# Performance work log

Hardware: AMD Instinct MI355X
Metric: run time of the kernel (lower is better)

The kernel has to match this reference:

```python
import math
import jax, jax.numpy as jnp
from jax import lax
import numpy as np

D_MODEL = 1024
BATCH = 2
SEQ = 8192
DEPTH = 2

N_META = 16
DN_HEAD_DIM = 128
DN_HEADS = D_MODEL // DN_HEAD_DIM
DN_KEY_DIM = DN_HEADS * DN_HEAD_DIM
DN_VAL_DIM = DN_HEADS * DN_HEAD_DIM
QKV_DIM = 2 * DN_KEY_DIM + DN_VAL_DIM
DN_CONV = 4
CHUNK = 64
LEAD_PAD = (-N_META) % CHUNK
POOL_GROUPS = 4
POOL_WINDOWS = (2, 4, 8, 16)
POOL_GROUP_DIM = D_MODEL // 8
POOL_WIDTH = POOL_GROUPS * POOL_GROUP_DIM
POOL_OUT_GROUP = D_MODEL // POOL_GROUPS
N_BRANCHES = 2
SPLIT_SIZES = (QKV_DIM, DN_VAL_DIM, DN_HEADS, DN_HEADS, POOL_WIDTH, N_BRANCHES * D_MODEL)
IN_DIM = QKV_DIM + DN_VAL_DIM + 2 * DN_HEADS + POOL_WIDTH + N_BRANCHES * D_MODEL
D_FF = 256 * ((8 * D_MODEL // 3 + 255) // 256)
FFN_CONV = 3
NORM_EPS = 1e-6


def rms_norm(x, gain):
    xf = x.astype(jnp.float32)
    y = xf * lax.rsqrt(jnp.mean(xf * xf, axis=-1, keepdims=True) + NORM_EPS) * gain.astype(jnp.float32)
    return y.astype(x.dtype)


def l2_normalize(x):
    xf = x.astype(jnp.float32)
    return xf * lax.rsqrt(jnp.sum(xf * xf, axis=-1, keepdims=True) + NORM_EPS)


def causal_depthwise_conv(x, w):
    k_width = w.shape[0]
    length = x.shape[1]
    xp = jnp.pad(x, ((0, 0), (k_width - 1, 0), (0, 0)))
    out = xp[:, 0:length] * w[0]
    for j in range(1, k_width):
        out = out + xp[:, j:j + length] * w[j]
    return out


def chunk_gated_delta_rule(q, k, v, g, beta):
    b, t, h, dk = k.shape
    dv = v.shape[-1]
    n = t // CHUNK

    def chunks(a):
        a = a.reshape((b, n, CHUNK, h) + a.shape[3:])
        return jnp.moveaxis(a, 3, 1)

    q = chunks(q) * (dk ** -0.5)
    k = chunks(k)
    v = chunks(v)
    beta = chunks(beta)
    g = lax.cumsum(chunks(g), axis=3)
    idx = jnp.arange(CHUNK)
    causal = idx[:, None] >= idx[None, :]
    strict = idx[:, None] > idx[None, :]
    decay = jnp.exp(jnp.where(causal, g[..., :, None] - g[..., None, :], -jnp.inf))
    kb = k * beta[..., None]
    lower = jnp.where(strict, jnp.einsum('bhncd,bhnsd->bhncs', kb, k) * decay, 0.0)
    eye = jnp.eye(CHUNK, dtype=lower.dtype)
    tinv = lax.linalg.triangular_solve(lower + eye, jnp.broadcast_to(eye, lower.shape),
                                       left_side=True, lower=True, unit_diagonal=True)
    u = jnp.einsum('bhncs,bhnsv->bhncv', tinv, v * beta[..., None])
    w = jnp.einsum('bhncs,bhnsd->bhncd', tinv, kb * jnp.exp(g)[..., None])
    qk = jnp.where(causal, jnp.einsum('bhncd,bhnsd->bhncs', q, k) * decay, 0.0)
    q_dec = q * jnp.exp(g)[..., None]
    k_dec = k * jnp.exp(g[..., -1:] - g)[..., None]
    g_tot = jnp.exp(g[..., -1])

    def step(state, inp):
        q_i, k_i, u_i, w_i, qk_i, gt_i = inp
        v_new = u_i - jnp.einsum('bhck,bhkv->bhcv', w_i, state)
        o_i = jnp.einsum('bhck,bhkv->bhcv', q_i, state) + jnp.einsum('bhcs,bhsv->bhcv', qk_i, v_new)
        state = state * gt_i[..., None, None] + jnp.einsum('bhck,bhcv->bhkv', k_i, v_new)
        return state, o_i

    xs = (jnp.moveaxis(q_dec, 2, 0), jnp.moveaxis(k_dec, 2, 0), jnp.moveaxis(u, 2, 0),
          jnp.moveaxis(w, 2, 0), jnp.moveaxis(qk, 2, 0), jnp.moveaxis(g_tot, 2, 0))
    state0 = jnp.zeros((b, h, dk, dv), jnp.float32)
    _, o = lax.scan(step, state0, xs)
    o = jnp.moveaxis(o, 0, 2)
    return jnp.moveaxis(o, 1, 3).reshape(b, t, h, dv)


def multiscale_causal_pool(p, w_pool, pool_scale):
    b, l, _ = p.shape
    pg = p.astype(jnp.float32).reshape(b, l, POOL_GROUPS, POOL_GROUP_DIM)
    csum = lax.cumsum(pg, axis=1)
    pos = jnp.arange(l)
    outs = []
    for gi, win in enumerate(POOL_WINDOWS):
        c = csum[:, :, gi]
        lagged = jnp.pad(c, ((0, 0), (win, 0), (0, 0)))[:, :l]
        count = jnp.minimum(pos + 1, win).astype(jnp.float32)[None, :, None]
        outs.append((c - lagged) / count - pg[:, :, gi])
    pooled = jnp.stack(outs, axis=2)
    y = jnp.einsum('blgc,gcd->blgd', pooled, w_pool.astype(jnp.float32)).reshape(b, l, D_MODEL)
    return (y * pool_scale.astype(jnp.float32)).astype(p.dtype)


def hybrid_mixer(u, w_in, conv_qkv, a_log, dt_bias, head_norm, w_pool, pool_scale, w_out):
    b, l, _ = u.shape
    proj = jnp.einsum('bld,dp->blp', u, w_in)
    offsets = [int(o) for o in np.cumsum(SPLIT_SIZES)[:-1]]
    qkv, z, b_raw, a_raw, pool_in, gate_pre = jnp.split(proj, offsets, axis=-1)
    qkv = jax.nn.silu(causal_depthwise_conv(qkv, conv_qkv))
    q, k, v = jnp.split(qkv, [DN_KEY_DIM, 2 * DN_KEY_DIM], axis=-1)
    q = l2_normalize(q.reshape(b, l, DN_HEADS, DN_HEAD_DIM))
    k = l2_normalize(k.reshape(b, l, DN_HEADS, DN_HEAD_DIM))
    v = v.reshape(b, l, DN_HEADS, DN_HEAD_DIM).astype(jnp.float32)
    beta = jax.nn.sigmoid(b_raw.astype(jnp.float32))
    g = -jnp.exp(a_log.astype(jnp.float32)) * jax.nn.softplus(
        a_raw.astype(jnp.float32) + dt_bias.astype(jnp.float32))
    pad_r = (-(LEAD_PAD + l)) % CHUNK

    def pad_t(a):
        return jnp.pad(a, [(0, 0), (LEAD_PAD, pad_r)] + [(0, 0)] * (a.ndim - 2))

    o = chunk_gated_delta_rule(pad_t(q), pad_t(k), pad_t(v), pad_t(g), pad_t(beta))
    o = o[:, LEAD_PAD:LEAD_PAD + l]
    zf = z.astype(jnp.float32).reshape(b, l, DN_HEADS, DN_HEAD_DIM)
    o = (o * lax.rsqrt(jnp.mean(o * o, axis=-1, keepdims=True) + NORM_EPS)
         * head_norm.astype(jnp.float32) * jax.nn.silu(zf))
    y_a = o.reshape(b, l, DN_VAL_DIM).astype(u.dtype)
    y_b = multiscale_causal_pool(pool_in, w_pool, pool_scale)
    g_a, g_b = jnp.split(jax.nn.sigmoid(gate_pre), 2, axis=-1)
    y = g_a * y_a + g_b * y_b
    return jnp.einsum('bld,de->ble', y, w_out)


def conv_gated_mlp(u, w_up, conv_ffn, w_down):
    hid = jnp.einsum('bld,df->blf', u, w_up)
    hid = causal_depthwise_conv(hid, conv_ffn)
    gate, val = jnp.split(hid, 2, axis=-1)
    return jnp.einsum('blf,fd->bld', jax.nn.silu(gate) * val, w_down)


def setup_inputs(seed: int = 0) -> dict:
    key = jax.random.key(seed)
    ks = jax.random.split(key, 16)
    f32 = jnp.float32

    def normal(k, shape, scale):
        return jax.random.normal(k, shape, f32) * scale

    x = normal(ks[0], (BATCH, SEQ, D_MODEL), 1.0)
    meta_tokens = normal(ks[1], (N_META, D_MODEL), 1.0)
    norm_mix = 1.0 + normal(ks[2], (DEPTH, D_MODEL), 0.02)
    w_in = normal(ks[3], (DEPTH, D_MODEL, IN_DIM), D_MODEL ** -0.5)
    conv_qkv = normal(ks[4], (DEPTH, DN_CONV, QKV_DIM), DN_CONV ** -0.5)
    a_log = jnp.log(jax.random.uniform(ks[5], (DEPTH, DN_HEADS), f32, 1.0, 16.0))
    dt = jnp.exp(jax.random.uniform(ks[6], (DEPTH, DN_HEADS), f32, math.log(1e-3), math.log(1e-1)))
    dt_bias = dt + jnp.log(-jnp.expm1(-dt))
    head_norm = 1.0 + normal(ks[7], (DEPTH, DN_HEAD_DIM), 0.02)
    w_pool = normal(ks[8], (DEPTH, POOL_GROUPS, POOL_GROUP_DIM, POOL_OUT_GROUP), POOL_GROUP_DIM ** -0.5)
    pool_scale = 1.0 + normal(ks[9], (DEPTH, D_MODEL), 0.02)
    w_out = normal(ks[10], (DEPTH, D_MODEL, D_MODEL), D_MODEL ** -0.5)
    norm_ffn = 1.0 + normal(ks[11], (DEPTH, D_MODEL), 0.02)
    w_up = normal(ks[12], (DEPTH, D_MODEL, 2 * D_FF), D_MODEL ** -0.5)
    conv_ffn = normal(ks[13], (DEPTH, FFN_CONV, 2 * D_FF), FFN_CONV ** -0.5)
    w_down = normal(ks[14], (DEPTH, D_FF, D_MODEL), D_FF ** -0.5)
    norm_final = 1.0 + normal(ks[15], (D_MODEL,), 0.02)
    return {'x': x, 'meta_tokens': meta_tokens, 'norm_mix': norm_mix, 'w_in': w_in,
            'conv_qkv': conv_qkv, 'a_log': a_log, 'dt_bias': dt_bias, 'head_norm': head_norm,
            'w_pool': w_pool, 'pool_scale': pool_scale, 'w_out': w_out, 'norm_ffn': norm_ffn,
            'w_up': w_up, 'conv_ffn': conv_ffn, 'w_down': w_down, 'norm_final': norm_final}


def reference(x, meta_tokens, norm_mix, w_in, conv_qkv, a_log, dt_bias, head_norm, w_pool,
              pool_scale, w_out, norm_ffn, w_up, conv_ffn, w_down, norm_final):
    b = x.shape[0]
    meta = jnp.broadcast_to(meta_tokens.astype(x.dtype)[None], (b, N_META, D_MODEL))
    h = jnp.concatenate([meta, x], axis=1)
    for layer in range(DEPTH):
        h = h + hybrid_mixer(rms_norm(h, norm_mix[layer]), w_in[layer], conv_qkv[layer], a_log[layer],
                             dt_bias[layer], head_norm[layer], w_pool[layer], pool_scale[layer], w_out[layer])
        h = h + conv_gated_mlp(rms_norm(h, norm_ffn[layer]), w_up[layer], conv_ffn[layer], w_down[layer])
    h = rms_norm(h, norm_final)
    return h[:, N_META:]
```

## Files before the change

kernel.hip:

```cpp
#include <hip/hip_runtime.h>
#include <hip/hip_cooperative_groups.h>
#include <cstdio>
namespace cg = cooperative_groups;
#ifndef PROBE
#define PROBE 0
#endif
#include <hip/hip_runtime.h>
namespace pg8 {
#define PG8_LAS __attribute__((address_space(3)))
typedef unsigned short bf16_t;
typedef short bf16x8 __attribute__((ext_vector_type(8)));
typedef float f32x4 __attribute__((ext_vector_type(4)));
typedef unsigned u32x4 __attribute__((ext_vector_type(4)));
constexpr int BM = 256, BK = 64, HALF = 128, HTB = HALF * BK * 2  , STAGE_BYTES = 8 * HTB, NXCD = 8, WGM = 8;

__host__ __device__ __forceinline__ int lds_byte(int r, int c) { const int st = (r >> 4) * 2 + (c >> 5), rr = r & 15, cc = c & 31, ob = rr * 64 + cc * 2; return st * 1024 + (ob ^ (((ob >> 9) & 1) << 5)); }
__host__ __device__ __forceinline__ void stage_rc(int b, int& R, int& C) { const int st = b / 1024, sb = b % 1024, swz = sb ^ (((sb >> 9) & 1) << 5); R = (st >> 1) * 16 + swz / 64; C = (st & 1) * 32 + (swz % 64) / 2; }
__host__ __device__ __forceinline__ int perm32(int rho) { const int n = rho >> 4, i = rho & 15; return 8 * (i >> 2) + 4 * n + (i & 3); }

struct Unit { int pm, pn; };
struct Gemm { const bf16_t* A; const bf16_t* Bt; int M, N, K, lda, ldb; };

struct StaticOrder {
    int nM, nN, nwg, G, c;
    __host__ __device__ void init(int M, int N, int G_, int c_) { nM = M / BM; nN = N / BM; nwg = nM * nN; G = G_; c = c_; }
    __host__ __device__ bool next(int i, Unit& u) const {
        const long L = (long)i * G + c; if (L >= nwg) return false;
        int wgid = (int)L; { const int q = nwg / NXCD, r = nwg % NXCD, xcd = wgid % NXCD, off = wgid / NXCD; wgid = (xcd < r ? xcd * (q + 1) : r * (q + 1) + (xcd - r) * q) + off; }
        const int nig = WGM * nN, gid = wgid / nig, fm = gid * WGM, gsz = (nM - fm) < WGM ? (nM - fm) : WGM;
        u.pm = fm + ((wgid % nig) % gsz); u.pn = (wgid % nig) / gsz; return true;
    }
    __device__ __forceinline__ void a_ready(const Unit&) const {}
    __device__ __forceinline__ void done(const Unit&) const {}
};

template <class Epi, class Sched>
__device__ __forceinline__ void gemm_phase(PG8_LAS unsigned char* lds, const Gemm g, const Sched& S, const Epi& E, int tid_in) {
    int tid = tid_in; asm volatile("" : "+v"(tid)); const int wid = __builtin_amdgcn_readfirstlane(tid >> 6), lane = tid & 63, wr = wid >> 2, wc = wid & 3, fr = lane & 15, fq = lane >> 4;
    const int K = g.K, nt = K / BK;
    unsigned voffA[2], voffB[2];
#pragma unroll
    for (int i = 0; i < 2; ++i) { int R, C; stage_rc(tid * 16 + i * 8192, R, C); const int Rb = Epi::PERM ? ((R & ~31) + perm32(R & 31)) : R;
        voffA[i] = (unsigned)(R * g.lda + C) * 2u; voffB[i] = (unsigned)(Rb * g.ldb + C) * 2u; }
    const size_t kstep = (size_t)(BK * 2);
    const size_t hstepA = (size_t)HALF * g.lda * 2, hstepB = (size_t)HALF * g.ldb * 2;
    const size_t tstepA = 2 * hstepA, tstepB = 2 * hstepB;
    const unsigned ldsw = (unsigned)wid * 1024u;
    const int aoff = lds_byte(wr * 64 + fr, fq * 8), boff = lds_byte(wc * 32 + fr, fq * 8);
#define PG8_SA(b, h) (((b) * 2 + (h)) * HTB)
#define PG8_SB(b, h) ((4 + (b) * 2 + (h)) * HTB)
#define PG8_STAGE(bufoff, gbase, voff) do { _Pragma("unroll") for (int _i = 0; _i < 2; ++_i) \
        __builtin_amdgcn_global_load_lds((const unsigned*)((const char*)(gbase) + (voff)[_i]), (PG8_LAS unsigned*)(lds + (bufoff) + ldsw + _i * 8192), 16, 0, 0); } while (0)
#define PG8_LDA(dst, b, h) do { _Pragma("unroll") for (int m = 0; m < 4; ++m) _Pragma("unroll") for (int k = 0; k < 2; ++k) dst[m][k] = *(const PG8_LAS bf16x8*)(lds + PG8_SA(b, h) + aoff + m * 2048 + k * 1024); } while (0)
#define PG8_LDB(dst, b, h) do { _Pragma("unroll") for (int n = 0; n < 2; ++n) _Pragma("unroll") for (int k = 0; k < 2; ++k) dst[n][k] = *(const PG8_LAS bf16x8*)(lds + PG8_SB(b, h) + boff + n * 2048 + k * 1024); } while (0)
#define PG8_MMA(ai, bj, At, Bt) do { __builtin_amdgcn_s_setprio(1); _Pragma("unroll") for (int m = 0; m < 4; ++m) _Pragma("unroll") for (int n = 0; n < 2; ++n) _Pragma("unroll") for (int k = 0; k < 2; ++k) \
        acc[ai][bj][m][n] = __builtin_amdgcn_mfma_f32_16x16x32_bf16(Bt[n][k], At[m][k], acc[ai][bj][m][n], 0, 0, 0); __builtin_amdgcn_s_setprio(0); } while (0)
#define PG8_WAIT_V(n) asm volatile("s_waitcnt vmcnt(" #n ")" ::: "memory")
#define PG8_WAIT_L(n) asm volatile("s_waitcnt lgkmcnt(" #n ")" ::: "memory")
#define PG8_BAR __builtin_amdgcn_s_barrier()
#define PG8_SCHED __builtin_amdgcn_sched_barrier(0)
    Unit cur, nxt; int ui = 0;
    if (!S.next(0, cur)) return;
    f32x4 acc[2][2][4][2];
#pragma unroll
    for (int a = 0; a < 2; ++a)
#pragma unroll
        for (int b = 0; b < 2; ++b)
#pragma unroll
            for (int m = 0; m < 4; ++m)
#pragma unroll
                for (int n = 0; n < 2; ++n) acc[a][b][m][n] = (f32x4){0.f, 0.f, 0.f, 0.f};
    bf16x8 At[4][2], B0[2][2], B1[2][2];
    const char* cA = (const char*)g.A + (size_t)cur.pm * tstepA; const char* cB = (const char*)g.Bt + (size_t)cur.pn * tstepB;
    S.a_ready(cur);
    PG8_STAGE(PG8_SB(0, 0), cB, voffB); PG8_STAGE(PG8_SA(0, 0), cA, voffA); PG8_STAGE(PG8_SB(0, 1), cB + hstepB, voffB); PG8_STAGE(PG8_SA(0, 1), cA + hstepA, voffA);
    if (wr == 1) PG8_BAR;
    PG8_WAIT_V(4); PG8_BAR;
    PG8_STAGE(PG8_SB(1, 0), cB + kstep, voffB); PG8_STAGE(PG8_SA(1, 0), cA + kstep, voffA); PG8_STAGE(PG8_SB(1, 1), cB + hstepB + kstep, voffB);
    PG8_WAIT_V(6); PG8_BAR;
    for (;;) {
        const bool has_next = S.next(ui + 1, nxt);
        const char* nA = has_next ? (const char*)g.A + (size_t)nxt.pm * tstepA : cA; const char* nB = has_next ? (const char*)g.Bt + (size_t)nxt.pn * tstepB : cB;
        for (int t = 0; t < nt; t += 2) {
            const bool last = (t == nt - 2);
            const char* a1 = cA + (size_t)(t + 1) * kstep;
            const char* a2 = last ? nA : cA + (size_t)(t + 2) * kstep; const char* b2 = last ? nB : cB + (size_t)(t + 2) * kstep;
            const char* a3 = a2 + kstep; const char* b3 = b2 + kstep;
            if (last && has_next) S.a_ready(nxt);
            PG8_LDB(B0, 0, 0); PG8_SCHED; PG8_LDA(At, 0, 0); PG8_STAGE(PG8_SA(1, 1), a1 + hstepA, voffA);
            PG8_WAIT_L(8); PG8_BAR; PG8_WAIT_L(0); PG8_MMA(0, 0, At, B0); PG8_BAR; PG8_SCHED;
            PG8_LDB(B1, 0, 1); PG8_STAGE(PG8_SB(0, 0), b2, voffB);
            PG8_BAR; PG8_WAIT_L(0); PG8_MMA(0, 1, At, B1); PG8_BAR;
            PG8_LDA(At, 0, 1); PG8_STAGE(PG8_SA(0, 0), a2, voffA);
            PG8_BAR; PG8_WAIT_L(0); PG8_MMA(1, 0, At, B0); PG8_BAR; PG8_SCHED;
            PG8_STAGE(PG8_SB(0, 1), b2 + hstepB, voffB);
            PG8_WAIT_V(6); PG8_BAR; PG8_MMA(1, 1, At, B1); PG8_BAR;
            PG8_LDB(B0, 1, 0); PG8_SCHED; PG8_LDA(At, 1, 0); PG8_STAGE(PG8_SA(0, 1), a2 + hstepA, voffA);
            PG8_WAIT_L(8); PG8_BAR; PG8_WAIT_L(0); PG8_MMA(0, 0, At, B0); PG8_BAR; PG8_SCHED;
            PG8_LDB(B1, 1, 1); PG8_STAGE(PG8_SB(1, 0), b3, voffB);
            PG8_BAR; PG8_WAIT_L(0); PG8_MMA(0, 1, At, B1); PG8_BAR;
            PG8_LDA(At, 1, 1); PG8_STAGE(PG8_SA(1, 0), a3, voffA);
            PG8_BAR; PG8_WAIT_L(0); PG8_MMA(1, 0, At, B0); PG8_BAR; PG8_SCHED;
            PG8_STAGE(PG8_SB(1, 1), b3 + hstepB, voffB);
            PG8_WAIT_V(6); PG8_BAR; PG8_MMA(1, 1, At, B1); PG8_BAR;
        }
        if constexpr (!Epi::AFTER_DRAIN) { E(acc, cur, wr, wc, fr, fq); S.done(cur); }
        if (!has_next) break;
#pragma unroll
        for (int a = 0; a < 2; ++a)
#pragma unroll
            for (int b = 0; b < 2; ++b)
#pragma unroll
                for (int m = 0; m < 4; ++m)
#pragma unroll
                    for (int n = 0; n < 2; ++n) acc[a][b][m][n] = (f32x4){0.f, 0.f, 0.f, 0.f};
        cur = nxt; cA = nA; cB = nB; ++ui;
    }
    PG8_WAIT_V(0);
    if (wr == 0) PG8_BAR;
    PG8_BAR;
    if constexpr (Epi::AFTER_DRAIN) { E.fused(acc, cur, wr, wc, fr, fq, lds, wid, lane); S.done(cur); }
#undef PG8_SA
#undef PG8_SB
#undef PG8_STAGE
#undef PG8_LDA
#undef PG8_LDB
#undef PG8_MMA
#undef PG8_WAIT_V
#undef PG8_WAIT_L
#undef PG8_BAR
#undef PG8_SCHED
}
}


#define XB_TMO      128
#define XB_XCNT(j)  (256  + 64 * (j))
#define XB_XSUB(j)  (1280 + 64 * (j))
#define XB_XGEN(j)  (2304 + 64 * (j))
#define XB_TOP      3328
#define XB_TOPGEN   3392
#define XCD_BAR_WORDS 3456
#define XB_SPIN_CAP (1u << 18)
#define LAS __attribute__((address_space(3)))

__device__ __forceinline__ unsigned xb_ld(unsigned* p)              { return __hip_atomic_load(p, __ATOMIC_RELAXED, __HIP_MEMORY_SCOPE_AGENT); }
__device__ __forceinline__ unsigned xb_add(unsigned* p, unsigned v) { return __hip_atomic_fetch_add(p, v, __ATOMIC_RELAXED, __HIP_MEMORY_SCOPE_AGENT); }
__device__ __forceinline__ unsigned xb_xcc_id() { return (unsigned)__builtin_amdgcn_s_getreg((3 << 11) | 20) & 0xFu; }
#define XB_SPIN(cond, bar) do { unsigned _sp = 0; while (cond) { __builtin_amdgcn_s_sleep(1); \
    if ((++_sp & 255u) == 0u) { if (xb_ld(&(bar)[XB_TMO])) break; if (_sp > XB_SPIN_CAP) { atomicAdd(&(bar)[XB_TMO], 1u); break; } } } } while (0)

struct XcdBarrier { unsigned* bar; unsigned x; volatile LAS unsigned* st; };
__device__ __forceinline__ XcdBarrier xcd_barrier_post(unsigned* bar, volatile LAS unsigned* st, bool t0) {
    XcdBarrier b; b.bar = bar; b.x = xb_xcc_id(); b.st = st;
    if (t0) (void)xb_add(&bar[XB_XCNT(b.x)], 1u);
    return b;
}
__device__ __forceinline__ void xcd_barrier_complete(unsigned* bar, unsigned x, unsigned& nloc, unsigned& nx) {
    const unsigned G = gridDim.x * gridDim.y * gridDim.z;
    unsigned sum, cnt, mine, sp = 0u;
    for (;;) {
        sum = 0u; cnt = 0u; mine = 0u;
#pragma unroll
        for (unsigned j = 0; j < 16; ++j) { const unsigned c = xb_ld(&bar[XB_XCNT(j)]); sum += c; cnt += (c > 0u) ? 1u : 0u; mine = (j == x) ? c : mine; }
        if (sum == G) break;
        __builtin_amdgcn_s_sleep(1);
        if ((++sp & 255u) == 0u) { if (xb_ld(&bar[XB_TMO])) break; if (sp > XB_SPIN_CAP) { atomicAdd(&bar[XB_TMO], 1u); break; } }
    }
    nloc = mine > 0u ? mine : 1u; nx = cnt > 0u ? cnt : 1u;
}
__device__ __forceinline__ void xcd_barrier(const XcdBarrier& b, bool t0) {
    asm volatile("s_waitcnt vmcnt(0)" ::: "memory");
    __syncthreads();
    if (t0) {
        unsigned* bar = b.bar;
        __builtin_amdgcn_s_waitcnt(0);
        unsigned nloc = b.st[0], nx = b.st[1];
        if (nloc == 0u) { xcd_barrier_complete(bar, b.x, nloc, nx); b.st[0] = nloc; b.st[1] = nx; }
        const unsigned old = xb_add(&bar[XB_XSUB(b.x)], 1u);
        const unsigned gen = old / nloc;
        if (old + 1u == (gen + 1u) * nloc) {
            __builtin_amdgcn_fence(__ATOMIC_RELEASE, "agent");
            asm volatile("s_waitcnt vmcnt(0)" ::: "memory");
            const unsigned og = xb_add(&bar[XB_TOP], 1u);
            const unsigned tg = og / nx;
            if (og + 1u == (tg + 1u) * nx) xb_add(&bar[XB_TOPGEN], 1u);
            else XB_SPIN(xb_ld(&bar[XB_TOPGEN]) == tg, bar);
            __builtin_amdgcn_fence(__ATOMIC_ACQUIRE, "agent");
            xb_add(&bar[XB_XGEN(b.x)], 1u);
            asm volatile("s_waitcnt vmcnt(0)" ::: "memory");
        } else {
            XB_SPIN(xb_ld(&bar[XB_XGEN(b.x)]) == gen, bar);
            __builtin_amdgcn_fence(__ATOMIC_ACQUIRE, "agent");
            asm volatile("s_waitcnt vmcnt(0)" ::: "memory");
        }
    }
    __syncthreads();
}

using pg8::bf16_t; using pg8::bf16x8; using pg8::f32x4; using pg8::u32x4;
typedef unsigned u32x2 __attribute__((ext_vector_type(2)));
typedef __bf16 bf16x2_t __attribute__((ext_vector_type(2)));
typedef float f32x2 __attribute__((ext_vector_type(2)));
#define DI __device__ __forceinline__

constexpr int MMAIN = 16384, MPAD = 16640, IN_DIM = 6672, DFF = 2816, FF2 = 5632;
constexpr size_t SZ_ACT = (size_t)MPAD * 1024 * 2;
constexpr size_t WS_WIN = 0;
constexpr size_t WS_WOUT = WS_WIN + (size_t)6656 * 1024 * 2;
constexpr size_t WS_WUP = WS_WOUT + (size_t)1024 * 1024 * 2;
constexpr size_t WS_WDN = WS_WUP + (size_t)5632 * 1024 * 2;
constexpr size_t WS_WPT = WS_WDN + (size_t)1024 * 2816 * 2;
constexpr size_t WS_U = WS_WPT + (size_t)4 * 256 * 128 * 2;
constexpr size_t WS_QB = WS_U + SZ_ACT;
constexpr size_t WS_KB = WS_QB + SZ_ACT;
constexpr size_t WS_VB = WS_KB + SZ_ACT;
constexpr size_t WS_WB = WS_VB + SZ_ACT;
constexpr size_t WS_KTB = WS_WB + SZ_ACT;
constexpr size_t WS_QKB = WS_KTB + SZ_ACT;
constexpr size_t WS_HALO = WS_QKB + (size_t)260 * 8 * 4096 * 2;
constexpr size_t WS_BA = WS_HALO + (size_t)260 * 2 * 5632 * 2;
constexpr size_t WS_HM = WS_BA + (size_t)MPAD * 16 * 4;
constexpr size_t WS_GT = WS_HM + (size_t)256 * 1024 * 4;
constexpr size_t WS_BAR = WS_GT + (size_t)260 * 8 * 4 + 64;
constexpr size_t WS_END = WS_BAR + (size_t)XCD_BAR_WORDS * 4;
static_assert(WS_QKB + (size_t)260 * 8 * 4096 * 2 - WS_QB == (size_t)MPAD * FF2 * 2, "hid overlay");
static_assert(WS_END <= 268435456ull, "workspace");
constexpr int LDS_BYTES = 131072 + 16;

struct Params {
    const float *x, *meta, *norm_mix, *w_in, *conv_qkv, *a_log, *dt_bias, *head_norm, *w_pool, *pool_scale, *w_out, *norm_ffn, *w_up, *conv_ffn, *w_down, *norm_final;
    float* out; unsigned char* ws; int wid0, pad0;
};

DI int opaque_tid(const Params& p) { int t = (p.wid0 << 6) | (int)__builtin_amdgcn_mbcnt_hi(~0u, __builtin_amdgcn_mbcnt_lo(~0u, 0u)); asm volatile("" : "+v"(t)); return t; }
DI unsigned pk2(float a, float b) { f32x2 v = {a, b}; bf16x2_t r = __builtin_convertvector(v, bf16x2_t); return __builtin_bit_cast(unsigned, r); }
DI bf16_t f2bf(float a) { return (bf16_t)(pk2(a, 0.f) & 0xffffu); }
DI float bflo(unsigned w) { return __uint_as_float(w << 16); }
DI float bfhi(unsigned w) { return __uint_as_float(w & 0xffff0000u); }
DI float bf2f(bf16_t b) { return __uint_as_float(((unsigned)b) << 16); }
DI bf16x8 pack8(f32x4 a, f32x4 b) { u32x4 w; w.x = pk2(a[0], a[1]); w.y = pk2(a[2], a[3]); w.z = pk2(b[0], b[1]); w.w = pk2(b[2], b[3]); return __builtin_bit_cast(bf16x8, w); }
DI f32x4 mfma16(bf16x8 a, bf16x8 b, f32x4 c) { return __builtin_amdgcn_mfma_f32_16x16x32_bf16(a, b, c, 0, 0, 0); }
DI float sigm(float x) { return 1.0f / (1.0f + __expf(-x)); }
DI float silu(float x) { return x / (1.0f + __expf(-x)); }
DI float wsum(float v) { v += __shfl_xor(v, 32); v += __shfl_xor(v, 16); v += __shfl_xor(v, 8); v += __shfl_xor(v, 4); v += __shfl_xor(v, 2); v += __shfl_xor(v, 1); return v; }
DI float* hrow(const Params& p, int r) { return r < MMAIN ? p.out + (size_t)r * 1024 : (float*)(p.ws + WS_HM) + (size_t)(r - MMAIN) * 1024; }

struct EpiQKV {
    static constexpr bool PERM = true, AFTER_DRAIN = false;
    bf16_t *Q, *halo;
    DI void operator()(const f32x4 (&acc)[2][2][4][2], const pg8::Unit& u, int wr, int wc, int fr, int fq) const {
        const int which = u.pn >> 2; bf16_t* base = Q + (size_t)which * (SZ_ACT / 2);
#pragma unroll
        for (int ai = 0; ai < 2; ++ai)
#pragma unroll
            for (int m = 0; m < 4; ++m) {
                const int cb = u.pm * 4 + ai * 2 + wr, rr = m * 16 + fr;
#pragma unroll
                for (int bj = 0; bj < 2; ++bj) {
                    const int head = (u.pn & 3) * 2 + bj, cc = wc * 32 + 8 * fq;
                    const f32x4 v0 = acc[ai][bj][m][0], v1 = acc[ai][bj][m][1];
                    u32x4 w; w.x = pk2(v0[0], v0[1]); w.y = pk2(v0[2], v0[3]); w.z = pk2(v1[0], v1[1]); w.w = pk2(v1[2], v1[3]);
                    *(u32x4*)(base + ((size_t)(cb * 8 + head) * 64 + rr) * 128 + cc) = w;
                    if (m == 3 && fr >= 13) *(u32x4*)(halo + ((size_t)cb * 3 + (rr - 61)) * 3072 + u.pn * 256 + bj * 128 + cc) = w;
                }
            }
    }
};
struct EpiZPG {
    static constexpr bool PERM = true, AFTER_DRAIN = false;
    bf16_t *QB0;
    DI void operator()(const f32x4 (&acc)[2][2][4][2], const pg8::Unit& u, int wr, int wc, int fr, int fq) const {
        const int ge4 = u.pn >= 4, ge6 = u.pn >= 6, ge10 = u.pn >= 10, idx = ge4 + ge6 + ge10, is1 = (idx == 1);
        const int slot = idx + 4 * is1, ld = 1024 >> is1, c0 = (u.pn - (4 * ge4 + 2 * ge6 + 4 * ge10)) * 256;
        bf16_t* base = QB0 + (size_t)slot * (SZ_ACT / 2);
#pragma unroll
        for (int ai = 0; ai < 2; ++ai)
#pragma unroll
            for (int m = 0; m < 4; ++m) {
                const int row = u.pm * 256 + ai * 128 + wr * 64 + m * 16 + fr;
#pragma unroll
                for (int bj = 0; bj < 2; ++bj) {
                    const f32x4 v0 = acc[ai][bj][m][0], v1 = acc[ai][bj][m][1];
                    u32x4 w; w.x = pk2(v0[0], v0[1]); w.y = pk2(v0[2], v0[3]); w.z = pk2(v1[0], v1[1]); w.w = pk2(v1[2], v1[3]);
                    *(u32x4*)(base + (size_t)row * ld + c0 + bj * 128 + wc * 32 + 8 * fq) = w;
                }
            }
    }
};
struct EpiHid {
    static constexpr bool PERM = true, AFTER_DRAIN = false;
    bf16_t *H, *halo;
    DI void operator()(const f32x4 (&acc)[2][2][4][2], const pg8::Unit& u, int wr, int wc, int fr, int fq) const {
#pragma unroll
        for (int ai = 0; ai < 2; ++ai)
#pragma unroll
            for (int m = 0; m < 4; ++m) {
                const int cb = u.pm * 4 + ai * 2 + wr, rr = m * 16 + fr, row = cb * 64 + rr;
#pragma unroll
                for (int bj = 0; bj < 2; ++bj) {
                    const int col = u.pn * 256 + bj * 128 + wc * 32 + 8 * fq;
                    const f32x4 v0 = acc[ai][bj][m][0], v1 = acc[ai][bj][m][1];
                    u32x4 w; w.x = pk2(v0[0], v0[1]); w.y = pk2(v0[2], v0[3]); w.z = pk2(v1[0], v1[1]); w.w = pk2(v1[2], v1[3]);
                    *(u32x4*)(H + (size_t)row * FF2 + col) = w;
                    if (m == 3 && fr >= 14) *(u32x4*)(halo + ((size_t)cb * 2 + (rr - 62)) * FF2 + col) = w;
                }
            }
    }
};
struct EpiRes {
    static constexpr bool PERM = false, AFTER_DRAIN = false;
    float *hmain, *hmeta;
    DI void operator()(const f32x4 (&acc)[2][2][4][2], const pg8::Unit& u, int wr, int wc, int fr, int fq) const {
        const int col0 = u.pn * 256 + wc * 32 + 4 * fq;
#pragma unroll
        for (int ai = 0; ai < 2; ++ai)
#pragma unroll
            for (int m = 0; m < 4; ++m) {
                const int row = u.pm * 256 + ai * 128 + wr * 64 + m * 16 + fr;
                float* rp = (row < MMAIN ? hmain + (size_t)row * 1024 : hmeta + (size_t)(row - MMAIN) * 1024) + col0;
#pragma unroll
                for (int bj = 0; bj < 2; ++bj)
#pragma unroll
                    for (int n = 0; n < 2; ++n) { f32x4* q = (f32x4*)(rp + bj * 128 + n * 16); *q = *q + acc[ai][bj][m][n]; }
            }
    }
};

DI void cvt_tile(const float* W, int ldw, int k0, int n0src, bf16_t* Bt, int ldb, int n0dst, float* tl, int tid) {
#pragma unroll
    for (int i = 0; i < 2; ++i) { const int kk = (tid >> 4) + 32 * i, c4 = (tid & 15) * 4;
        const float4 v = *(const float4*)(W + (size_t)(k0 + kk) * ldw + n0src + c4);
        tl[kk * 65 + c4 + 0] = v.x; tl[kk * 65 + c4 + 1] = v.y; tl[kk * 65 + c4 + 2] = v.z; tl[kk * 65 + c4 + 3] = v.w; }
    __syncthreads();
    { const int nn = tid >> 3, k8 = (tid & 7) * 8; float f[8];
#pragma unroll
      for (int j = 0; j < 8; ++j) f[j] = tl[(k8 + j) * 65 + nn];
      u32x4 w; w.x = pk2(f[0], f[1]); w.y = pk2(f[2], f[3]); w.z = pk2(f[4], f[5]); w.w = pk2(f[6], f[7]);
      *(u32x4*)(Bt + (size_t)(n0dst + nn) * ldb + k0 + k8) = w; }
    __syncthreads();
}
DI void convert_weights(const Params& p, int layer, unsigned char* smem, int tid) {
    float* tl = (float*)smem;
    const float* win = p.w_in + (size_t)layer * 1024 * IN_DIM; const float* wout = p.w_out + (size_t)layer * 1024 * 1024;
    const float* wup = p.w_up + (size_t)layer * 1024 * FF2; const float* wdn = p.w_down + (size_t)layer * DFF * 1024; const float* wpl = p.w_pool + (size_t)layer * 4 * 128 * 256;
    bf16_t* Win = (bf16_t*)(p.ws + WS_WIN); bf16_t* Wout = (bf16_t*)(p.ws + WS_WOUT); bf16_t* Wup = (bf16_t*)(p.ws + WS_WUP); bf16_t* Wdn = (bf16_t*)(p.ws + WS_WDN); bf16_t* Wpt = (bf16_t*)(p.ws + WS_WPT);
    for (int t = blockIdx.x; t < 4064; t += gridDim.x) {
        if (t < 1664) { const int kt = t / 104, nt = t % 104, n0 = nt * 64; cvt_tile(win, IN_DIM, kt * 64, n0 + (n0 >= 4096 ? 16 : 0), Win, 1024, n0, tl, tid); }
        else if (t < 1920) { const int q = t - 1664; cvt_tile(wout, 1024, (q >> 4) * 64, (q & 15) * 64, Wout, 1024, (q & 15) * 64, tl, tid); }
        else if (t < 3328) { const int q = t - 1920, kt = q / 88, nt = q % 88; cvt_tile(wup, FF2, kt * 64, nt * 64, Wup, 1024, nt * 64, tl, tid); }
        else if (t < 4032) { const int q = t - 3328, kt = q >> 4, nt = q & 15; cvt_tile(wdn, 1024, kt * 64, nt * 64, Wdn, DFF, nt * 64, tl, tid); }
        else { const int q = t - 4032, g = q >> 3, kt = (q >> 2) & 1, nt = q & 3; cvt_tile(wpl + (size_t)g * 128 * 256, 256, kt * 64, nt * 64, Wpt + (size_t)g * 256 * 128, 128, nt * 64, tl, tid); }
    }
}

DI void phase_norm(const Params& p, int layer, int which, unsigned char* smem) {
    const int tid = opaque_tid(p), lane = tid & 63, wid = tid >> 6;
    float* wba = (float*)smem;
    float* BA = (float*)(p.ws + WS_BA); bf16_t* U = (bf16_t*)(p.ws + WS_U);
    if (which == 0) {
        convert_weights(p, layer, smem, tid);
        __syncthreads();
        const float* win = p.w_in + (size_t)layer * 1024 * IN_DIM;
        for (int e = tid; e < 4096; e += 512) { const int k = e >> 2, j4 = (e & 3) * 4; *(float4*)(wba + k * 20 + j4) = *(const float4*)(win + (size_t)k * IN_DIM + 4096 + j4); }
        __syncthreads();
    }
    const float* gain = (which == 0 ? p.norm_mix : p.norm_ffn) + layer * 1024;
    const bool init = (layer == 0 && which == 0);
    for (int r = blockIdx.x * 8 + wid; r < MPAD; r += gridDim.x * 8) {
        const float* src;
        if (init) { if (r < MMAIN) src = p.x + (size_t)r * 1024; else { const int rm = r - MMAIN, s = rm & 63; src = (rm < 128 && s >= 48) ? p.meta + (size_t)(s - 48) * 1024 : nullptr; } }
        else src = hrow(p, r);
        float v[16]; float ss = 0.f;
#pragma unroll
        for (int i = 0; i < 16; ++i) { v[i] = src ? src[lane + 64 * i] : 0.f; ss += v[i] * v[i]; }
        if (init) { float* hr = hrow(p, r);
#pragma unroll
            for (int i = 0; i < 16; ++i) hr[lane + 64 * i] = v[i]; }
        ss = wsum(ss);
        const float rstd = rsqrtf(ss * (1.0f / 1024.0f) + 1e-6f);
#pragma unroll
        for (int i = 0; i < 16; ++i) { v[i] = v[i] * rstd * gain[lane + 64 * i]; U[(size_t)r * 1024 + lane + 64 * i] = f2bf(v[i]); }
        if (which == 0) {
            float acc[16]; int vz = 0; asm volatile("" : "+v"(vz)); const float* wbz = wba + vz;
#pragma unroll
            for (int j = 0; j < 16; ++j) acc[j] = 0.f;
#pragma unroll
            for (int i = 0; i < 16; ++i) { const float* wr_ = wbz + (lane + 64 * i) * 20;
#pragma unroll
                for (int j4 = 0; j4 < 4; ++j4) { const float4 w = *(const float4*)(wr_ + 4 * j4);
                    acc[4 * j4 + 0] += v[i] * w.x; acc[4 * j4 + 1] += v[i] * w.y; acc[4 * j4 + 2] += v[i] * w.z; acc[4 * j4 + 3] += v[i] * w.w; } }
            float o = 0.f;
#pragma unroll
            for (int j = 0; j < 16; ++j) { const float s = wsum(acc[j]); o = (lane == j) ? s : o; }
            if (lane < 16) BA[(size_t)r * 16 + lane] = o;
        }
    }
}
DI void phase_final(const Params& p) {
    const int tid = opaque_tid(p), lane = tid & 63, wid = tid >> 6;
    for (int r = blockIdx.x * 8 + wid; r < MMAIN; r += gridDim.x * 8) {
        float* hr = p.out + (size_t)r * 1024; float v[16]; float ss = 0.f;
#pragma unroll
        for (int i = 0; i < 16; ++i) { v[i] = hr[lane + 64 * i]; ss += v[i] * v[i]; }
        ss = wsum(ss); const float rstd = rsqrtf(ss * (1.0f / 1024.0f) + 1e-6f);
#pragma unroll
        for (int i = 0; i < 16; ++i) hr[lane + 64 * i] = v[i] * rstd * p.norm_final[lane + 64 * i];
    }
}

DI void phase_p3(const Params& p, int layer, unsigned char* smem) {
    const int tid = opaque_tid(p), lane = tid & 63, wid = tid >> 6; int q4 = lane >> 4, l16 = lane & 15;
    bf16_t* qs = (bf16_t*)(smem); bf16_t* ks = (bf16_t*)(smem + 17408); bf16_t* vbT = (bf16_t*)(smem + 34816); bf16_t* kgT = (bf16_t*)(smem + 53248);
    float* Lm = (float*)(smem + 71680); bf16_t* Tb = (bf16_t*)(smem + 89088); float* sc = (float*)(smem + 98304);
    bf16_t* QB = (bf16_t*)(p.ws + WS_QB); bf16_t* KB = (bf16_t*)(p.ws + WS_KB); bf16_t* VB = (bf16_t*)(p.ws + WS_VB); bf16_t* WB = (bf16_t*)(p.ws + WS_WB);
    bf16_t* KTB = (bf16_t*)(p.ws + WS_KTB); bf16_t* QKB = (bf16_t*)(p.ws + WS_QKB); const bf16_t* HALO = (const bf16_t*)(p.ws + WS_HALO);
    const float* BA = (const float*)(p.ws + WS_BA); float* GT = (float*)(p.ws + WS_GT);
    const float* cw = p.conv_qkv + (size_t)layer * 4 * 3072;
    const float SCALE = 0.08838834764831845f;
    for (int item = blockIdx.x; item < 258 * 8; item += gridDim.x) {
        const int cb = item >> 3, h = item & 7;
        int b, c; if (cb < 256) { b = cb >> 7; c = (cb & 127) + 1; } else { b = cb - 256; c = 0; }
        const int prev_cb = (c == 0) ? -1 : (c == 1 ? 256 + b : cb - 1);
        const size_t blk = (size_t)item * 8192;
        if (wid == 0) {
            const int row = cb * 64 + lane;
            const float braw = BA[(size_t)row * 16 + h], araw = BA[(size_t)row * 16 + 8 + h];
            float beta = 1.0f / (1.0f + expf(-braw));
            const float xx = araw + p.dt_bias[layer * 8 + h]; const float sp = xx > 20.f ? xx : log1pf(expf(xx));
            float g = -expf(p.a_log[layer * 8 + h]) * sp;
            if (c == 0 && lane < 48) { g = 0.f; beta = 0.f; }
            float G = g;
#pragma unroll
            for (int off = 1; off < 64; off <<= 1) { const float t = __shfl_up(G, off); if (lane >= off) G += t; }
            const float Gl = __shfl(G, 63);
            sc[lane] = beta; sc[64 + lane] = G; sc[128 + lane] = expf(G); sc[192 + lane] = expf(Gl - G);
            if (lane == 63) GT[item] = expf(G);
        }
        __syncthreads();
        {
            const int c0 = 2 * lane, r0 = 8 * wid;
            float wq[4][2], wk[4][2], wv[4][2];
#pragma unroll
            for (int j = 0; j < 4; ++j)
#pragma unroll
                for (int e = 0; e < 2; ++e) { wq[j][e] = cw[j * 3072 + h * 128 + c0 + e]; wk[j][e] = cw[j * 3072 + 1024 + h * 128 + c0 + e]; wv[j][e] = cw[j * 3072 + 2048 + h * 128 + c0 + e]; }
            unsigned xq[11], xk[11], xv[11];
#pragma unroll
            for (int i = 0; i < 11; ++i) { const int rr = r0 - 3 + i;
                if (rr >= 0) { xq[i] = *(const unsigned*)(QB + blk + rr * 128 + c0); xk[i] = *(const unsigned*)(KB + blk + rr * 128 + c0); xv[i] = *(const unsigned*)(VB + blk + rr * 128 + c0); }
                else if (prev_cb >= 0) { const bf16_t* hp = HALO + ((size_t)prev_cb * 3 + (rr + 3)) * 3072 + h * 128 + c0; xq[i] = *(const unsigned*)hp; xk[i] = *(const unsigned*)(hp + 1024); xv[i] = *(const unsigned*)(hp + 2048); }
                else { xq[i] = 0u; xk[i] = 0u; xv[i] = 0u; } }
#pragma unroll
            for (int i = 0; i < 8; ++i) {
                const int r = r0 + i;
                float cq0 = 0.f, cq1 = 0.f, ck0 = 0.f, ck1 = 0.f, cv0 = 0.f, cv1 = 0.f;
#pragma unroll
                for (int j = 0; j < 4; ++j) { cq0 += wq[j][0] * bflo(xq[i + j]); cq1 += wq[j][1] * bfhi(xq[i + j]); ck0 += wk[j][0] * bflo(xk[i + j]); ck1 += wk[j][1] * bfhi(xk[i + j]);
                    cv0 += wv[j][0] * bflo(xv[i + j]); cv1 += wv[j][1] * bfhi(xv[i + j]); }
                cq0 = silu(cq0); cq1 = silu(cq1); ck0 = silu(ck0); ck1 = silu(ck1); cv0 = silu(cv0); cv1 = silu(cv1);
                const float sq = wsum(cq0 * cq0 + cq1 * cq1), sk = wsum(ck0 * ck0 + ck1 * ck1);
                const float rq = rsqrtf(sq + 1e-6f), rk = rsqrtf(sk + 1e-6f);
                cq0 *= rq; cq1 *= rq; ck0 *= rk; ck1 *= rk;
                const float beta = sc[r], eg = sc[128 + r];
                *(unsigned*)(qs + r * 136 + c0) = pk2(cq0, cq1); *(unsigned*)(ks + r * 136 + c0) = pk2(ck0, ck1);
                vbT[(c0 + 0) * 72 + r] = f2bf(cv0 * beta); vbT[(c0 + 1) * 72 + r] = f2bf(cv1 * beta);
                kgT[(c0 + 0) * 72 + r] = f2bf(ck0 * beta * eg); kgT[(c0 + 1) * 72 + r] = f2bf(ck1 * beta * eg);
            }
        }
        __syncthreads();
        { int lz = lane; asm volatile("" : "+v"(lz)); q4 = lz >> 4; l16 = lz & 15; }
        if (wid < 4) {
            const int mt = wid; bf16x8 a[4];
#pragma unroll
            for (int kb = 0; kb < 4; ++kb) a[kb] = *(const bf16x8*)(ks + (16 * mt + l16) * 136 + 32 * kb + 8 * q4);
            for (int nt = 0; nt <= mt; ++nt) {
                f32x4 d = {0.f, 0.f, 0.f, 0.f};
#pragma unroll
                for (int kb = 0; kb < 4; ++kb) d = mfma16(a[kb], *(const bf16x8*)(ks + (16 * nt + l16) * 136 + 32 * kb + 8 * q4), d);
                const int j_ = 16 * nt + l16; const float Gj = sc[64 + j_];
#pragma unroll
                for (int i = 0; i < 4; ++i) { const int i_ = 16 * mt + 4 * q4 + i; Lm[i_ * 68 + j_] = (i_ > j_) ? sc[i_] * d[i] * expf(sc[64 + i_] - Gj) : 0.f; }
            }
        } else {
            const int nti = wid - 4; bf16x8 bq[4]; f32x4 d[4];
#pragma unroll
            for (int kb = 0; kb < 4; ++kb) bq[kb] = *(const bf16x8*)(qs + (16 * nti + l16) * 136 + 32 * kb + 8 * q4);
            const int i_ = 16 * nti + l16; const float Gi = sc[64 + i_];
#pragma unroll
            for (int mtj = 0; mtj < 4; ++mtj) {
                f32x4 t = {0.f, 0.f, 0.f, 0.f};
                if (mtj <= nti) {
#pragma unroll
                    for (int kb = 0; kb < 4; ++kb) t = mfma16(*(const bf16x8*)(ks + (16 * mtj + l16) * 136 + 32 * kb + 8 * q4), bq[kb], t);
#pragma unroll
                    for (int i = 0; i < 4; ++i) { const int j_ = 16 * mtj + 4 * q4 + i; t[i] = (i_ >= j_) ? t[i] * SCALE * expf(Gi - sc[64 + j_]) : 0.f; }
                }
                d[mtj] = t;
            }
            *(bf16x8*)(QKB + (size_t)item * 4096 + ((nti * 2 + 0) * 64 + lane) * 8) = pack8(d[0], d[1]);
            *(bf16x8*)(QKB + (size_t)item * 4096 + ((nti * 2 + 1) * 64 + lane) * 8) = pack8(d[2], d[3]);
        }
        __syncthreads();
        if (wid == 0) {
            float t[64]; int vz; asm volatile("v_mov_b32 %0, 0" : "=v"(vz));
            const float* Lv = Lm + vz;
#pragma unroll
            for (int i = 0; i < 64; ++i) {
                float a0 = 0.f, a1 = 0.f, a2 = 0.f, a3 = 0.f;
#pragma unroll
                for (int s4 = 0; s4 < i; s4 += 4) { const float4 l = *(const float4*)(Lv + i * 68 + s4);
                    a0 += l.x * t[s4]; if (s4 + 1 < i) a1 += l.y * t[s4 + 1]; if (s4 + 2 < i) a2 += l.z * t[s4 + 2]; if (s4 + 3 < i) a3 += l.w * t[s4 + 3]; }
                t[i] = ((i == lane) ? 1.f : 0.f) - ((a0 + a1) + (a2 + a3));
                if ((i & 1) == 1) asm volatile("" ::: "memory");
            }
#pragma unroll
            for (int i = 0; i < 64; ++i) Tb[i * 72 + lane] = f2bf(t[i]);
        } else {
            { int lz = lane; asm volatile("" : "+v"(lz)); q4 = lz >> 4; l16 = lz & 15; }
            for (int f = wid - 1; f < 32; f += 7) {
                if (f < 16) {
                    const int mt = f >> 2, kb = f & 3, row = 16 * mt + l16; const float s = SCALE * sc[128 + row];
                    const u32x2 lo = *(const u32x2*)(qs + row * 136 + 32 * kb + 4 * q4), hi = *(const u32x2*)(qs + row * 136 + 32 * kb + 16 + 4 * q4);
                    u32x4 w; w.x = pk2(bflo(lo.x) * s, bfhi(lo.x) * s); w.y = pk2(bflo(lo.y) * s, bfhi(lo.y) * s); w.z = pk2(bflo(hi.x) * s, bfhi(hi.x) * s); w.w = pk2(bflo(hi.y) * s, bfhi(hi.y) * s);
                    *(u32x4*)(QB + blk + (f * 64 + lane) * 8) = w;
                } else {
                    const int ff = f - 16, mtd = ff >> 1, kb2 = ff & 1, dk = 16 * mtd + l16; float v[8];
#pragma unroll
                    for (int j = 0; j < 8; ++j) { const int tok = 32 * kb2 + 16 * (j >> 2) + 4 * q4 + (j & 3); v[j] = bf2f(ks[tok * 136 + dk]) * sc[192 + tok]; }
                    u32x4 w; w.x = pk2(v[0], v[1]); w.y = pk2(v[2], v[3]); w.z = pk2(v[4], v[5]); w.w = pk2(v[6], v[7]);
                    *(u32x4*)(KTB + blk + (ff * 64 + lane) * 8) = w;
                }
            }
        }
        __syncthreads();
        { int lz = lane; asm volatile("" : "+v"(lz)); q4 = lz >> 4; l16 = lz & 15; }
        {
            const int nt = wid; bf16x8 bv[2]; f32x4 d[4];
#pragma unroll
            for (int kb2 = 0; kb2 < 2; ++kb2) bv[kb2] = *(const bf16x8*)(vbT + (16 * nt + l16) * 72 + 32 * kb2 + 8 * q4);
#pragma unroll
            for (int mt = 0; mt < 4; ++mt) { f32x4 t = {0.f, 0.f, 0.f, 0.f};
#pragma unroll
                for (int kb2 = 0; kb2 < 2; ++kb2) t = mfma16(*(const bf16x8*)(Tb + (16 * mt + l16) * 72 + 32 * kb2 + 8 * q4), bv[kb2], t);
                d[mt] = t; }
            *(bf16x8*)(VB + blk + nt * 1024 + lane * 16) = pack8(d[0], d[1]);
            *(bf16x8*)(VB + blk + nt * 1024 + lane * 16 + 8) = pack8(d[2], d[3]);
        }
        {
            const int mtt = wid & 3, half = wid >> 2; bf16x8 bt[2]; f32x4 d[4];
#pragma unroll
            for (int kb2 = 0; kb2 < 2; ++kb2) bt[kb2] = *(const bf16x8*)(Tb + (16 * mtt + l16) * 72 + 32 * kb2 + 8 * q4);
#pragma unroll
            for (int m4 = 0; m4 < 4; ++m4) { const int mtd = 4 * half + m4; f32x4 t = {0.f, 0.f, 0.f, 0.f};
#pragma unroll
                for (int kb2 = 0; kb2 < 2; ++kb2) t = mfma16(*(const bf16x8*)(kgT + (16 * mtd + l16) * 72 + 32 * kb2 + 8 * q4), bt[kb2], t);
                d[m4] = t; }
            *(bf16x8*)(WB + blk + ((mtt * 4 + 2 * half + 0) * 64 + lane) * 8) = pack8(d[0], d[1]);
            *(bf16x8*)(WB + blk + ((mtt * 4 + 2 * half + 1) * 64 + lane) * 8) = pack8(d[2], d[3]);
        }
        __syncthreads();
    }
}

DI void scan_step(const unsigned char* buf, f32x4 (&S)[8], bf16_t* op, int lane) {
    const bf16x8* Wf = (const bf16x8*)(buf) + lane; const bf16x8* Qf = (const bf16x8*)(buf + 16384) + lane;
    const bf16x8* Kf = (const bf16x8*)(buf + 32768) + lane; const bf16x8* Pf = (const bf16x8*)(buf + 49152) + lane;
#define SC_SB() __builtin_amdgcn_sched_barrier(0)
    bf16x8 fa[16], fb[16], Sb[4], Vb[2]; f32x4 vn[4], o[4];
#pragma unroll
    for (int f = 0; f < 16; ++f) fa[f] = Wf[f * 64];
#pragma unroll
    for (int kb = 0; kb < 4; ++kb) Sb[kb] = pack8(S[2 * kb], S[2 * kb + 1]);
    SC_SB();
#pragma unroll
    for (int f = 0; f < 16; ++f) fb[f] = Qf[f * 64];
    SC_SB();
    const u32x4 u0 = *(const u32x4*)(buf + 57344 + lane * 32), u1 = *(const u32x4*)(buf + 57344 + lane * 32 + 16); const float gt = *(const float*)(buf + 57344 + 2048);
    const unsigned uw[8] = {u0.x, u0.y, u0.z, u0.w, u1.x, u1.y, u1.z, u1.w};
#pragma unroll
    for (int mt = 0; mt < 4; ++mt) { f32x4 a = {0.f, 0.f, 0.f, 0.f};
#pragma unroll
        for (int kb = 0; kb < 4; ++kb) a = mfma16(fa[mt * 4 + kb], Sb[kb], a);
        vn[mt][0] = bflo(uw[2 * mt]) - a[0]; vn[mt][1] = bfhi(uw[2 * mt]) - a[1]; vn[mt][2] = bflo(uw[2 * mt + 1]) - a[2]; vn[mt][3] = bfhi(uw[2 * mt + 1]) - a[3]; }
    SC_SB();
#pragma unroll
    for (int f = 0; f < 8; ++f) fa[f] = Pf[f * 64];
#pragma unroll
    for (int f = 0; f < 8; ++f) fa[8 + f] = Kf[f * 64];
    Vb[0] = pack8(vn[0], vn[1]); Vb[1] = pack8(vn[2], vn[3]);
    SC_SB();
#pragma unroll
    for (int mt = 0; mt < 4; ++mt) { f32x4 a = {0.f, 0.f, 0.f, 0.f};
#pragma unroll
        for (int kb = 0; kb < 4; ++kb) a = mfma16(fb[mt * 4 + kb], Sb[kb], a);
        o[mt] = a; }
    SC_SB();
#pragma unroll
    for (int f = 0; f < 8; ++f) fb[f] = Kf[(8 + f) * 64];
    SC_SB();
#pragma unroll
    for (int mt = 0; mt < 4; ++mt) { f32x4 a = o[mt];
#pragma unroll
        for (int kb2 = 0; kb2 < 2; ++kb2) a = mfma16(fa[mt * 2 + kb2], Vb[kb2], a);
        o[mt] = a; }
#pragma unroll
    for (int mtd = 0; mtd < 4; ++mtd) { f32x4 a = S[mtd] * gt;
#pragma unroll
        for (int kb2 = 0; kb2 < 2; ++kb2) a = mfma16(fa[8 + mtd * 2 + kb2], Vb[kb2], a);
        S[mtd] = a; }
    SC_SB();
#pragma unroll
    for (int mtd = 4; mtd < 8; ++mtd) { f32x4 a = S[mtd] * gt;
#pragma unroll
        for (int kb2 = 0; kb2 < 2; ++kb2) a = mfma16(fb[(mtd - 4) * 2 + kb2], Vb[kb2], a);
        S[mtd] = a; }
#pragma unroll
    for (int mt = 0; mt < 4; ++mt)
#pragma unroll
        for (int i = 0; i < 4; ++i) op[(size_t)(16 * mt + i) * 1024] = f2bf(o[mt][i]);
#undef SC_SB
}
#define SC_BAR() do { asm volatile("s_waitcnt lgkmcnt(0)" ::: "memory"); __builtin_amdgcn_s_barrier(); asm volatile("" ::: "memory"); } while (0)
DI void phase_scan(const Params& p, unsigned char* smem) {
    if (blockIdx.x >= 128) return;
    const int tid = opaque_tid(p), lane = tid & 63, wid = __builtin_amdgcn_readfirstlane(tid >> 6), q4 = lane >> 4, l16 = lane & 15;
    const int bx = blockIdx.x & 7, by = blockIdx.x >> 3, nt = by & 7, g = bx + 8 * (by >> 3), b = g >> 3, h = g & 7;
    constexpr int BUFB = 59904;
#define SC_CB(c) (((c) == 0) ? 256 + b : 128 * b + (c) - 1)
    if (wid != 0) {
        const int r = wid - 1, rr = r >> 1, slot = 3 * (rr == 0) + 4 * (rr == 2) + 5 * (rr == 3), isq = (rr == 3);
        const unsigned char* sb = p.ws + WS_QB + (size_t)slot * SZ_ACT + (size_t)(r & 1) * 8192 + lane * 16;
        const unsigned char* ub = p.ws + WS_VB + nt * 2048 + lane * 32; const float* GT = (const float*)(p.ws + WS_GT);
        const size_t istride = (size_t)16384 >> isq;
        unsigned char* d0 = smem + r * 8192 + lane * 16; unsigned char* d1 = d0 + BUFB;
        unsigned char* e0 = smem + 57344 + lane * 32; unsigned char* e1 = e0 + BUFB;
        u32x4 ra[8], rb[8], rc[8], rd[8]; u32x4 xa[2], xb[2], xc[2], xd[2]; float ga = 0.f, gb = 0.f, gc = 0.f, gd = 0.f;
#define SC_LOAD(dst, xd_, gd_, c) do { const int cc_ = (c) < 129 ? (c) : 128; const int it_ = SC_CB(cc_) * 8 + h; const unsigned char* s_ = sb + (size_t)it_ * istride; \
        _Pragma("unroll") for (int i_ = 0; i_ < 8; ++i_) dst[i_] = *(const u32x4*)(s_ + i_ * 1024); \
        if (r == 6) { const unsigned char* us_ = ub + (size_t)it_ * 16384; xd_[0] = *(const u32x4*)us_; xd_[1] = *(const u32x4*)(us_ + 16); gd_ = GT[it_]; } } while (0)
#define SC_WRITE(dptr, eptr, src, xs_, gs_) do { _Pragma("unroll") for (int i_ = 0; i_ < 8; ++i_) *(u32x4*)((dptr) + i_ * 1024) = src[i_]; \
        if (r == 6) { *(u32x4*)(eptr) = xs_[0]; *(u32x4*)((eptr) + 16) = xs_[1]; if (lane == 0) *(float*)((eptr) + 2048) = gs_; } } while (0)
        SC_LOAD(ra, xa, ga, 0); SC_WRITE(d0, e0, ra, xa, ga); SC_LOAD(ra, xa, ga, 1); SC_LOAD(rb, xb, gb, 2); SC_LOAD(rc, xc, gc, 3); SC_LOAD(rd, xd, gd, 4);
        SC_BAR();
        for (int c = 0; c < 128; c += 4) {
            SC_WRITE(d1, e1, ra, xa, ga); SC_LOAD(ra, xa, ga, c + 5); SC_BAR();
            SC_WRITE(d0, e0, rb, xb, gb); SC_LOAD(rb, xb, gb, c + 6); SC_BAR();
            SC_WRITE(d1, e1, rc, xc, gc); SC_LOAD(rc, xc, gc, c + 7); SC_BAR();
            SC_WRITE(d0, e0, rd, xd, gd); SC_LOAD(rd, xd, gd, c + 8); SC_BAR();
        }
        SC_BAR();
    } else {
        __builtin_amdgcn_s_setprio(3);
        bf16_t* OB = (bf16_t*)(p.ws + WS_KB) + (size_t)(4 * q4) * 1024 + h * 128 + 16 * nt + l16;
        f32x4 S[8];
#pragma unroll
        for (int i = 0; i < 8; ++i) S[i] = (f32x4){0.f, 0.f, 0.f, 0.f};
        SC_BAR();
        for (int c = 0; c < 128; c += 2) {
            scan_step(smem, S, OB + (size_t)(SC_CB(c) * 64) * 1024, lane); SC_BAR();
            scan_step(smem + BUFB, S, OB + (size_t)(SC_CB(c + 1) * 64) * 1024, lane); SC_BAR();
        }
        scan_step(smem, S, OB + (size_t)(SC_CB(128) * 64) * 1024, lane);
        SC_BAR();
        __builtin_amdgcn_s_setprio(0);
    }
#undef SC_LOAD
#undef SC_WRITE
#undef SC_CB
}

DI void phase_combine(const Params& p, int layer, unsigned char* smem) {
    const int tid0 = opaque_tid(p);
    bf16_t* pl = (bf16_t*)smem;
    float* rs = (float*)(smem + 66560);
    const bf16_t* OB = (const bf16_t*)(p.ws + WS_KB); const bf16_t* ZB = (const bf16_t*)(p.ws + WS_QB); const bf16_t* GA = (const bf16_t*)(p.ws + WS_VB); const bf16_t* GB = (const bf16_t*)(p.ws + WS_WB);
    const bf16_t* PB = (const bf16_t*)(p.ws + WS_QKB); bf16_t* YB = (bf16_t*)(p.ws + WS_KTB); const bf16_t* WPT = (const bf16_t*)(p.ws + WS_WPT);
    const float* hn = p.head_norm + layer * 128; const float* psc = p.pool_scale + layer * 1024;
    for (int cb = blockIdx.x; cb < 260; cb += gridDim.x) {
        int tid = tid0; asm volatile("" : "+v"(tid));
        const int lane = tid & 63, wid = tid >> 6, q4 = lane >> 4, l16 = lane & 15;
        if (cb >= 258) { const u32x4 z = {0u, 0u, 0u, 0u};
            for (int e = tid; e < 64 * 128; e += 512) *(u32x4*)(YB + (size_t)cb * 65536 + e * 8) = z;
            continue; }
        const bool meta = cb >= 256; const int b = meta ? cb - 256 : (cb >> 7);
#pragma unroll
        for (int rr = 0; rr < 8; ++rr) { const int t = 8 * wid + rr; const bf16_t* op = OB + (size_t)(cb * 64 + t) * 1024 + lane * 16;
            const u32x4 a = *(const u32x4*)op, c = *(const u32x4*)(op + 8);
            float ss = bflo(a.x) * bflo(a.x) + bfhi(a.x) * bfhi(a.x) + bflo(a.y) * bflo(a.y) + bfhi(a.y) * bfhi(a.y) + bflo(a.z) * bflo(a.z) + bfhi(a.z) * bfhi(a.z) + bflo(a.w) * bflo(a.w) + bfhi(a.w) * bfhi(a.w)
                     + bflo(c.x) * bflo(c.x) + bfhi(c.x) * bfhi(c.x) + bflo(c.y) * bflo(c.y) + bfhi(c.y) * bfhi(c.y) + bflo(c.z) * bflo(c.z) + bfhi(c.z) * bfhi(c.z) + bflo(c.w) * bflo(c.w) + bfhi(c.w) * bfhi(c.w);
            ss += __shfl_xor(ss, 1); ss += __shfl_xor(ss, 2); ss += __shfl_xor(ss, 4);
            if ((lane & 7) == 0) rs[t * 8 + (lane >> 3)] = rsqrtf(ss * (1.0f / 128.0f) + 1e-6f); }
        { const int t = tid >> 3, row0 = cb * 64 + t, pt = t - 48;
#pragma unroll
          for (int it = 0; it < 8; ++it) { const int g = it & 3, c8 = (tid & 7) + 8 * (it >> 2), win = 2 << g;
            int row = row0; asm volatile("" : "+v"(row));
            const int im = row - 8192 * b;
            u32x4 v[16];
#pragma unroll
            for (int d = 0; d < 16; ++d) if (d < win) {
                const bool ok = meta ? (d <= pt) : true; int pr; if (meta || im - d >= 0) pr = row - d; else pr = MMAIN + 64 * b + 64 + (im - d);
                v[d] = ok ? *(const u32x4*)(PB + (size_t)pr * 512 + g * 128 + c8 * 8) : (u32x4){0u, 0u, 0u, 0u}; }
            float acc[8];
#pragma unroll
            for (int j = 0; j < 8; ++j) acc[j] = 0.f;
#pragma unroll
            for (int d = 0; d < 16; ++d) if (d < win) { acc[0] += bflo(v[d].x); acc[1] += bfhi(v[d].x); acc[2] += bflo(v[d].y); acc[3] += bfhi(v[d].y); acc[4] += bflo(v[d].z); acc[5] += bfhi(v[d].z); acc[6] += bflo(v[d].w); acc[7] += bfhi(v[d].w); }
            int cnt = win; if (meta) { cnt = pt + 1 < win ? pt + 1 : win; if (cnt < 1) cnt = 1; }
            const float inv = 1.0f / (float)cnt; u32x4 w;
            w.x = pk2(acc[0] * inv - bflo(v[0].x), acc[1] * inv - bfhi(v[0].x)); w.y = pk2(acc[2] * inv - bflo(v[0].y), acc[3] * inv - bfhi(v[0].y));
            w.z = pk2(acc[4] * inv - bflo(v[0].z), acc[5] * inv - bfhi(v[0].z)); w.w = pk2(acc[6] * inv - bflo(v[0].w), acc[7] * inv - bfhi(v[0].w));
            *(u32x4*)(pl + t * 520 + g * 128 + c8 * 8) = w; asm volatile("" ::: "memory"); } }
        __syncthreads();
        { const int g = wid >> 1, colbase = 128 * wid; const bf16_t* wp = WPT + (size_t)g * 256 * 128 + (size_t)(colbase & 255) * 128;
#pragma unroll 1
          for (int j = 0; j < 4; ++j) { bf16x8 a0[4], a1[4];
              const int ca = 32 * j + 8 * (l16 >> 2) + (l16 & 3);
#pragma unroll
              for (int kb = 0; kb < 4; ++kb) { a0[kb] = *(const bf16x8*)(wp + ca * 128 + 32 * kb + 8 * q4); a1[kb] = *(const bf16x8*)(wp + (ca + 4) * 128 + 32 * kb + 8 * q4); }
              const int c0 = colbase + 32 * j + 8 * q4;
              const f32x4 hn0 = *(const f32x4*)(hn + (c0 & 127)), hn1 = *(const f32x4*)(hn + (c0 & 127) + 4), ps0 = *(const f32x4*)(psc + c0), ps1 = *(const f32x4*)(psc + c0 + 4);
              u32x4 o4[4], z4[4], a4[4], b4[4];
#pragma unroll
              for (int ntt = 0; ntt < 4; ++ntt) { const int t = 16 * ntt + l16; const size_t off = (size_t)(cb * 64 + t) * 1024 + c0;
                  if (!(meta && t < 48)) { o4[ntt] = *(const u32x4*)(OB + off); z4[ntt] = *(const u32x4*)(ZB + off); a4[ntt] = *(const u32x4*)(GA + off); b4[ntt] = *(const u32x4*)(GB + off); }
                  else { o4[ntt] = (u32x4){0u, 0u, 0u, 0u}; z4[ntt] = o4[ntt]; a4[ntt] = o4[ntt]; b4[ntt] = o4[ntt]; } }
#pragma unroll
              for (int ntt = 0; ntt < 4; ++ntt) { f32x4 d0 = {0.f, 0.f, 0.f, 0.f}, d1 = {0.f, 0.f, 0.f, 0.f};
#pragma unroll
                  for (int kb = 0; kb < 4; ++kb) { const bf16x8 bb = *(const bf16x8*)(pl + (16 * ntt + l16) * 520 + g * 128 + 32 * kb + 8 * q4); d0 = mfma16(a0[kb], bb, d0); d1 = mfma16(a1[kb], bb, d1); }
                  const int t = 16 * ntt + l16; const size_t off = (size_t)(cb * 64 + t) * 1024 + c0; u32x4 yo = {0u, 0u, 0u, 0u};
                  if (!(meta && t < 48)) {
                      const float rq = rs[t * 8 + wid];
                      const unsigned ow[4] = {o4[ntt].x, o4[ntt].y, o4[ntt].z, o4[ntt].w}, zw[4] = {z4[ntt].x, z4[ntt].y, z4[ntt].z, z4[ntt].w};
                      const unsigned aw[4] = {a4[ntt].x, a4[ntt].y, a4[ntt].z, a4[ntt].w}, bw[4] = {b4[ntt].x, b4[ntt].y, b4[ntt].z, b4[ntt].w};
                      float y[8];
#pragma unroll
                      for (int e = 0; e < 8; ++e) { const float ov = (e & 1) ? bfhi(ow[e >> 1]) : bflo(ow[e >> 1]), zv = (e & 1) ? bfhi(zw[e >> 1]) : bflo(zw[e >> 1]);
                          const float av = (e & 1) ? bfhi(aw[e >> 1]) : bflo(aw[e >> 1]), bv = (e & 1) ? bfhi(bw[e >> 1]) : bflo(bw[e >> 1]);
                          const float hv = e < 4 ? hn0[e & 3] : hn1[e & 3], pv = e < 4 ? ps0[e & 3] : ps1[e & 3], dv = e < 4 ? d0[e & 3] : d1[e & 3];
                          y[e] = sigm(av) * (ov * rq * hv * silu(zv)) + sigm(bv) * (dv * pv); }
                      yo.x = pk2(y[0], y[1]); yo.y = pk2(y[2], y[3]); yo.z = pk2(y[4], y[5]); yo.w = pk2(y[6], y[7]); }
                  *(u32x4*)(YB + off) = yo; } } }
        __syncthreads();
    }
}

DI void phase_convact(const Params& p, int layer) {
    const int tid = opaque_tid(p);
    bf16_t* HID = (bf16_t*)(p.ws + WS_QB); const bf16_t* HALO = (const bf16_t*)(p.ws + WS_HALO);
    const float* cw = p.conv_ffn + (size_t)layer * 3 * FF2;
    if (tid >= 352) return;
    const int j0 = tid * 8;
    float wg[3][8], wv[3][8];
#pragma unroll
    for (int j = 0; j < 3; ++j)
#pragma unroll
        for (int e = 0; e < 8; ++e) { wg[j][e] = cw[j * FF2 + j0 + e]; wv[j][e] = cw[j * FF2 + DFF + j0 + e]; }
    for (int cb = blockIdx.x; cb < 258; cb += gridDim.x) {
        const bool meta = cb >= 256; const int prev = meta ? -1 : ((cb & 127) == 0 ? 256 + (cb >> 7) : cb - 1);
        float g1[8], g2[8], v1[8], v2[8];
        if (prev >= 0) { const bf16_t* hp = HALO + (size_t)prev * 2 * FF2;
            const u32x4 a = *(const u32x4*)(hp + j0), c = *(const u32x4*)(hp + DFF + j0), a1 = *(const u32x4*)(hp + FF2 + j0), c1 = *(const u32x4*)(hp + FF2 + DFF + j0);
            g2[0] = bflo(a.x); g2[1] = bfhi(a.x); g2[2] = bflo(a.y); g2[3] = bfhi(a.y); g2[4] = bflo(a.z); g2[5] = bfhi(a.z); g2[6] = bflo(a.w); g2[7] = bfhi(a.w);
            v2[0] = bflo(c.x); v2[1] = bfhi(c.x); v2[2] = bflo(c.y); v2[3] = bfhi(c.y); v2[4] = bflo(c.z); v2[5] = bfhi(c.z); v2[6] = bflo(c.w); v2[7] = bfhi(c.w);
            g1[0] = bflo(a1.x); g1[1] = bfhi(a1.x); g1[2] = bflo(a1.y); g1[3] = bfhi(a1.y); g1[4] = bflo(a1.z); g1[5] = bfhi(a1.z); g1[6] = bflo(a1.w); g1[7] = bfhi(a1.w);
            v1[0] = bflo(c1.x); v1[1] = bfhi(c1.x); v1[2] = bflo(c1.y); v1[3] = bfhi(c1.y); v1[4] = bflo(c1.z); v1[5] = bfhi(c1.z); v1[6] = bflo(c1.w); v1[7] = bfhi(c1.w);
        } else {
#pragma unroll
            for (int e = 0; e < 8; ++e) { g1[e] = 0.f; g2[e] = 0.f; v1[e] = 0.f; v2[e] = 0.f; } }
        for (int tb = meta ? 48 : 0; tb < 64; tb += 8) {
            u32x4 rg[8], rv[8];
#pragma unroll
            for (int i = 0; i < 8; ++i) { const bf16_t* hp = HID + (size_t)(cb * 64 + tb + i) * FF2 + j0; rg[i] = *(const u32x4*)hp; rv[i] = *(const u32x4*)(hp + DFF); }
#pragma unroll
            for (int i = 0; i < 8; ++i) {
                const float g0[8] = {bflo(rg[i].x), bfhi(rg[i].x), bflo(rg[i].y), bfhi(rg[i].y), bflo(rg[i].z), bfhi(rg[i].z), bflo(rg[i].w), bfhi(rg[i].w)};
                const float v0[8] = {bflo(rv[i].x), bfhi(rv[i].x), bflo(rv[i].y), bfhi(rv[i].y), bflo(rv[i].z), bfhi(rv[i].z), bflo(rv[i].w), bfhi(rv[i].w)};
                float a[8];
#pragma unroll
                for (int e = 0; e < 8; ++e) { const float cg = wg[0][e] * g2[e] + wg[1][e] * g1[e] + wg[2][e] * g0[e], cv = wv[0][e] * v2[e] + wv[1][e] * v1[e] + wv[2][e] * v0[e];
                    a[e] = silu(cg) * cv; g2[e] = g1[e]; g1[e] = g0[e]; v2[e] = v1[e]; v1[e] = v0[e]; }
                u32x4 w; w.x = pk2(a[0], a[1]); w.y = pk2(a[2], a[3]); w.z = pk2(a[4], a[5]); w.w = pk2(a[6], a[7]);
                *(u32x4*)(HID + (size_t)(cb * 64 + tb + i) * FF2 + j0) = w;
            }
        }
    }
}

__global__ void __launch_bounds__(512, 2) mega_fwd(Params p0) {
    extern __shared__ __attribute__((aligned(16))) unsigned char smem[];
    cg::grid_group grid = cg::this_grid();
    PG8_LAS unsigned char* lds = (PG8_LAS unsigned char*)smem;
    const int G = (int)gridDim.x, c = (int)blockIdx.x;
    Params p = p0; p.wid0 = __builtin_amdgcn_readfirstlane((int)threadIdx.x >> 6);
    const bool t0 = (threadIdx.x == 0);
    volatile LAS unsigned* xst = (volatile LAS unsigned*)(lds + 131072);
    if (threadIdx.x < 4) xst[threadIdx.x] = 0u;
    __syncthreads();
    const XcdBarrier xbar = xcd_barrier_post((unsigned*)(p0.ws + WS_BAR), xst, t0);
    bool first_seam = true;
#define GSYNC() do { if (first_seam) { grid.sync(); first_seam = false; } else xcd_barrier(xbar, (p.wid0 == 0) && (__builtin_amdgcn_mbcnt_hi(~0u, __builtin_amdgcn_mbcnt_lo(~0u, 0u)) == 0u)); } while (0)
#define FRESH() do { size_t z_ = 0; asm volatile("" : "+s"(z_)); p.ws = p0.ws + z_; p.out = p0.out + z_; } while (0)
#define WSP(off) ((bf16_t*)(p.ws + (off)))
#pragma unroll 1
    for (int layer = 0; layer < 2; ++layer) {
        FRESH(); phase_norm(p, layer, 0, smem); GSYNC();
#if PROBE == 6
        FRESH(); phase_norm(p, layer, 0, smem); GSYNC();
#endif
        FRESH();
        { pg8::Gemm g{WSP(WS_U), WSP(WS_WIN), MPAD, 3072, 1024, 1024, 1024}; pg8::StaticOrder S; S.init(MPAD, 3072, G, c); EpiQKV E{WSP(WS_QB), WSP(WS_HALO)}; pg8::gemm_phase<EpiQKV, pg8::StaticOrder>(lds, g, S, E, opaque_tid(p)); }
        GSYNC();
        FRESH(); phase_p3(p, layer, smem); GSYNC();
#if PROBE == 2
        FRESH();
        { pg8::Gemm g{WSP(WS_U), WSP(WS_WIN), MPAD, 3072, 1024, 1024, 1024}; pg8::StaticOrder S; S.init(MPAD, 3072, G, c); EpiQKV E{WSP(WS_QB), WSP(WS_HALO)}; pg8::gemm_phase<EpiQKV, pg8::StaticOrder>(lds, g, S, E, opaque_tid(p)); }
        GSYNC();
        FRESH(); phase_p3(p, layer, smem); GSYNC();
#endif
        FRESH(); phase_scan(p, smem); GSYNC();
#if PROBE == 3
        FRESH(); phase_scan(p, smem); GSYNC();
#endif
        FRESH();
        { pg8::Gemm g{WSP(WS_U), WSP(WS_WIN) + (size_t)3072 * 1024, MPAD, 3584, 1024, 1024, 1024}; pg8::StaticOrder S; S.init(MPAD, 3584, G, c); EpiZPG E{WSP(WS_QB)}; pg8::gemm_phase<EpiZPG, pg8::StaticOrder>(lds, g, S, E, opaque_tid(p)); }
        GSYNC();
        FRESH(); phase_combine(p, layer, smem); GSYNC();
#if PROBE == 4
        FRESH(); phase_combine(p, layer, smem); GSYNC();
#endif
        FRESH();
        { pg8::Gemm g{WSP(WS_KTB), WSP(WS_WOUT), MPAD, 1024, 1024, 1024, 1024}; pg8::StaticOrder S; S.init(MPAD, 1024, G, c); EpiRes E{p.out, (float*)(p.ws + WS_HM)}; pg8::gemm_phase<EpiRes, pg8::StaticOrder>(lds, g, S, E, opaque_tid(p)); }
        GSYNC();
        FRESH(); phase_norm(p, layer, 1, smem); GSYNC();
        FRESH();
        { pg8::Gemm g{WSP(WS_U), WSP(WS_WUP), MPAD, FF2, 1024, 1024, 1024}; pg8::StaticOrder S; S.init(MPAD, FF2, G, c); EpiHid E{WSP(WS_QB), WSP(WS_HALO)}; pg8::gemm_phase<EpiHid, pg8::StaticOrder>(lds, g, S, E, opaque_tid(p)); }
        GSYNC();
#if PROBE == 7
        FRESH();
        { pg8::Gemm g{WSP(WS_U), WSP(WS_WUP), MPAD, FF2, 1024, 1024, 1024}; pg8::StaticOrder S; S.init(MPAD, FF2, G, c); EpiHid E{WSP(WS_QB), WSP(WS_HALO)}; pg8::gemm_phase<EpiHid, pg8::StaticOrder>(lds, g, S, E, opaque_tid(p)); }
        GSYNC();
#endif
        FRESH(); phase_convact(p, layer); GSYNC();
#if PROBE == 5
        FRESH();
        { pg8::Gemm g{WSP(WS_U), WSP(WS_WUP), MPAD, FF2, 1024, 1024, 1024}; pg8::StaticOrder S; S.init(MPAD, FF2, G, c); EpiHid E{WSP(WS_QB), WSP(WS_HALO)}; pg8::gemm_phase<EpiHid, pg8::StaticOrder>(lds, g, S, E, opaque_tid(p)); }
        GSYNC();
        FRESH(); phase_convact(p, layer); GSYNC();
#endif
        FRESH();
        { pg8::Gemm g{WSP(WS_QB), WSP(WS_WDN), MPAD, 1024, DFF, FF2, DFF}; pg8::StaticOrder S; S.init(MPAD, 1024, G, c); EpiRes E{p.out, (float*)(p.ws + WS_HM)}; pg8::gemm_phase<EpiRes, pg8::StaticOrder>(lds, g, S, E, opaque_tid(p)); }
        GSYNC();
    }
#if PROBE == 8
    for (int i = 0; i < 20; ++i) GSYNC();
#endif
    FRESH(); phase_final(p);
#undef FRESH
#undef WSP
#undef GSYNC
}

extern "C" void kernel_launch(void* const* d_in, const int* in_sizes, int n_in, void* d_out, int out_size, void* d_ws, size_t ws_size, hipStream_t stream) {
    static int grid_blocks = 0;
    if (!grid_blocks) {
        int dev = 0, cus = 0, per_cu = 0;
        hipGetDevice(&dev);
        hipDeviceGetAttribute(&cus, hipDeviceAttributeMultiprocessorCount, dev);
        if (hipFuncSetAttribute((const void*)mega_fwd, hipFuncAttributeMaxDynamicSharedMemorySize, LDS_BYTES) != hipSuccess) fprintf(stderr, "hipFuncSetAttribute failed\n");
        hipOccupancyMaxActiveBlocksPerMultiprocessor(&per_cu, (const void*)mega_fwd, 512, LDS_BYTES);
        if (per_cu < 1) { fprintf(stderr, "occupancy query reports %d blocks/CU\n", per_cu); per_cu = 1; }
        if (per_cu > 1) per_cu = 1;
        grid_blocks = cus * per_cu;
        if (ws_size < WS_END) fprintf(stderr, "workspace too small: %zu < %zu\n", ws_size, (size_t)WS_END);
    }
    Params p{};
    p.x = (const float*)d_in[0]; p.meta = (const float*)d_in[1]; p.norm_mix = (const float*)d_in[2]; p.w_in = (const float*)d_in[3]; p.conv_qkv = (const float*)d_in[4];
    p.a_log = (const float*)d_in[5]; p.dt_bias = (const float*)d_in[6]; p.head_norm = (const float*)d_in[7]; p.w_pool = (const float*)d_in[8]; p.pool_scale = (const float*)d_in[9];
    p.w_out = (const float*)d_in[10]; p.norm_ffn = (const float*)d_in[11]; p.w_up = (const float*)d_in[12]; p.conv_ffn = (const float*)d_in[13]; p.w_down = (const float*)d_in[14]; p.norm_final = (const float*)d_in[15];
    p.out = (float*)d_out; p.ws = (unsigned char*)d_ws;
    (void)hipMemsetAsync((unsigned char*)d_ws + WS_BAR, 0, (size_t)XCD_BAR_WORDS * 4, stream);
    void* args[] = {&p};
    hipError_t e = hipLaunchCooperativeKernel((const void*)mega_fwd, dim3(grid_blocks), dim3(512), args, LDS_BYTES, stream);
    if (e != hipSuccess) fprintf(stderr, "cooperative launch failed: %s (grid %d)\n", hipGetErrorString(e), grid_blocks);
}
```

Before: 2.668 ms.

## Split meta-token rows into small dedicated GEMM and pipeline several phases

The GEMMs now cover only the main sequence rows (MMAIN instead of MPAD). The padded meta-token rows go through a separate small MFMA meta_gemm with split-K and custom stores, so the padded 256-row tile is no longer computed. Weight conversion now software-prefetches the next tile, the norm phase prefetches the next row, and the conv path in the scan is restructured so that halo and row loads are issued before the barrier and reductions are batched across rows. Smaller edits use the rcp intrinsic in sigmoid/silu, replace the first-seam flag with an unconditional grid.sync, and add probe variants.

```diff
diff --git a/kernel.hip b/kernel.hip
--- a/kernel.hip
+++ b/kernel.hip
@@ -233,7 +233,8 @@
     float* out; unsigned char* ws; int wid0, pad0;
 };
 
-DI int opaque_tid(const Params& p) { int t = (p.wid0 << 6) | (int)__builtin_amdgcn_mbcnt_hi(~0u, __builtin_amdgcn_mbcnt_lo(~0u, 0u)); asm volatile("" : "+v"(t)); return t; }
+DI int lane_id_fresh() { int l; asm volatile("v_mbcnt_lo_u32_b32 %0, -1, 0\n\tv_mbcnt_hi_u32_b32 %0, -1, %0" : "=&v"(l)); return l; }
+DI int opaque_tid(const Params& p) { return (p.wid0 << 6) | lane_id_fresh(); }
 DI unsigned pk2(float a, float b) { f32x2 v = {a, b}; bf16x2_t r = __builtin_convertvector(v, bf16x2_t); return __builtin_bit_cast(unsigned, r); }
 DI bf16_t f2bf(float a) { return (bf16_t)(pk2(a, 0.f) & 0xffffu); }
 DI float bflo(unsigned w) { return __uint_as_float(w << 16); }
@@ -241,8 +242,8 @@
 DI float bf2f(bf16_t b) { return __uint_as_float(((unsigned)b) << 16); }
 DI bf16x8 pack8(f32x4 a, f32x4 b) { u32x4 w; w.x = pk2(a[0], a[1]); w.y = pk2(a[2], a[3]); w.z = pk2(b[0], b[1]); w.w = pk2(b[2], b[3]); return __builtin_bit_cast(bf16x8, w); }
 DI f32x4 mfma16(bf16x8 a, bf16x8 b, f32x4 c) { return __builtin_amdgcn_mfma_f32_16x16x32_bf16(a, b, c, 0, 0, 0); }
-DI float sigm(float x) { return 1.0f / (1.0f + __expf(-x)); }
-DI float silu(float x) { return x / (1.0f + __expf(-x)); }
+DI float sigm(float x) { return __builtin_amdgcn_rcpf(1.0f + __expf(-x)); }
+DI float silu(float x) { return x * __builtin_amdgcn_rcpf(1.0f + __expf(-x)); }
 DI float wsum(float v) { v += __shfl_xor(v, 32); v += __shfl_xor(v, 16); v += __shfl_xor(v, 8); v += __shfl_xor(v, 4); v += __shfl_xor(v, 2); v += __shfl_xor(v, 1); return v; }
 DI float* hrow(const Params& p, int r) { return r < MMAIN ? p.out + (size_t)r * 1024 : (float*)(p.ws + WS_HM) + (size_t)(r - MMAIN) * 1024; }
 
@@ -310,7 +311,7 @@
 };
 struct EpiRes {
     static constexpr bool PERM = false, AFTER_DRAIN = false;
-    float *hmain, *hmeta;
+    float *hmain, *hmeta; float scale;
     DI void operator()(const f32x4 (&acc)[2][2][4][2], const pg8::Unit& u, int wr, int wc, int fr, int fq) const {
         const int col0 = u.pn * 256 + wc * 32 + 4 * fq;
 #pragma unroll
@@ -322,44 +323,94 @@
 #pragma unroll
                 for (int bj = 0; bj < 2; ++bj)
 #pragma unroll
-                    for (int n = 0; n < 2; ++n) { f32x4* q = (f32x4*)(rp + bj * 128 + n * 16); *q = *q + acc[ai][bj][m][n]; }
+                    for (int n = 0; n < 2; ++n) { f32x4* q = (f32x4*)(rp + bj * 128 + n * 16); *q = *q + acc[ai][bj][m][n] * scale; }
             }
     }
 };
 
-DI void cvt_tile(const float* W, int ldw, int k0, int n0src, bf16_t* Bt, int ldb, int n0dst, float* tl, int tid) {
-#pragma unroll
-    for (int i = 0; i < 2; ++i) { const int kk = (tid >> 4) + 32 * i, c4 = (tid & 15) * 4;
-        const float4 v = *(const float4*)(W + (size_t)(k0 + kk) * ldw + n0src + c4);
-        tl[kk * 65 + c4 + 0] = v.x; tl[kk * 65 + c4 + 1] = v.y; tl[kk * 65 + c4 + 2] = v.z; tl[kk * 65 + c4 + 3] = v.w; }
-    __syncthreads();
-    { const int nn = tid >> 3, k8 = (tid & 7) * 8; float f[8];
-#pragma unroll
-      for (int j = 0; j < 8; ++j) f[j] = tl[(k8 + j) * 65 + nn];
-      u32x4 w; w.x = pk2(f[0], f[1]); w.y = pk2(f[2], f[3]); w.z = pk2(f[4], f[5]); w.w = pk2(f[6], f[7]);
-      *(u32x4*)(Bt + (size_t)(n0dst + nn) * ldb + k0 + k8) = w; }
-    __syncthreads();
-}
-DI void convert_weights(const Params& p, int layer, unsigned char* smem, int tid) {
-    float* tl = (float*)smem;
+struct MstQKV { bf16_t *Q, *halo; DI void operator()(int b, int i, int col, float v) const {
+    const int which = col >> 10, head = (col >> 7) & 7, cc = col & 127, cb = 256 + b, rr = 48 + i; const bf16_t w = f2bf(v);
+    Q[(size_t)which * (SZ_ACT / 2) + ((size_t)(cb * 8 + head) * 64 + rr) * 128 + cc] = w;
+    if (rr >= 61) halo[((size_t)cb * 3 + rr - 61) * 3072 + col] = w; } };
+struct MstZPG { bf16_t* QB0; DI void operator()(int b, int i, int col, float v) const {
+    const int ge1 = col >= 1024, ge2 = col >= 1536, ge3 = col >= 2560, idx = ge1 + ge2 + ge3, is1 = (idx == 1);
+    const int slot = idx + 4 * is1, ld = 1024 >> is1, c = col - (1024 * ge1 + 512 * ge2 + 1024 * ge3); const size_t row = MMAIN + 64 * b + 48 + i;
+    QB0[(size_t)slot * (SZ_ACT / 2) + row * ld + c] = f2bf(v); } };
+struct MstRes { float* hm; DI void operator()(int b, int i, int col, float v) const { hm[(size_t)(64 * b + 48 + i) * 1024 + col] += v; } };
+struct MstHid { bf16_t *H, *halo; DI void operator()(int b, int i, int col, float v) const {
+    const size_t row = MMAIN + 64 * b + 48 + i; const int rr = 48 + i; const bf16_t w = f2bf(v);
+    H[row * FF2 + col] = w; if (rr >= 62) halo[((size_t)(256 + b) * 2 + rr - 62) * FF2 + col] = w; } };
+template <class St> DI void meta_gemm(unsigned char* smem, const bf16_t* A, int lda, const bf16_t* Bt, int ldb, int K, int nitems, const St& st, int tid) {
+    const int lane = tid & 63, wid = tid >> 6, q4 = lane >> 4, l16 = lane & 15, nt = wid & 3, kh = wid >> 2;
+    float* red = (float*)smem + (nt * 64 + lane) * 8;
+    for (int it = (int)gridDim.x - 1 - (int)blockIdx.x; it < nitems; it += gridDim.x) {
+        const int n0 = it * 64 + 16 * nt;
+        const bf16_t* a0 = A + (size_t)(MMAIN + 48 + l16) * lda + 8 * q4; const bf16_t* a1 = a0 + (size_t)64 * lda;
+        const bf16_t* bp = Bt + (size_t)(n0 + l16) * ldb + 8 * q4;
+        const int kbeg = kh * (K / 2), kend = kbeg + K / 2;
+        f32x4 d0 = {0.f, 0.f, 0.f, 0.f}, d1 = {0.f, 0.f, 0.f, 0.f};
+        for (int k = kbeg; k < kend; k += 128) { bf16x8 fa0[4], fa1[4], fb[4];
+#pragma unroll
+            for (int s = 0; s < 4; ++s) { fa0[s] = *(const bf16x8*)(a0 + k + 32 * s); fa1[s] = *(const bf16x8*)(a1 + k + 32 * s); fb[s] = *(const bf16x8*)(bp + k + 32 * s); }
+#pragma unroll
+            for (int s = 0; s < 4; ++s) { d0 = mfma16(fa0[s], fb[s], d0); d1 = mfma16(fa1[s], fb[s], d1); } }
+        if (kh == 1) { *(f32x4*)red = d0; *(f32x4*)(red + 4) = d1; }
+        __syncthreads();
+        if (kh == 0) { d0 += *(const f32x4*)red; d1 += *(const f32x4*)(red + 4);
+#pragma unroll
+            for (int e = 0; e < 4; ++e) { st(0, 4 * q4 + e, n0 + l16, d0[e]); st(1, 4 * q4 + e, n0 + l16, d1[e]); } }
+        __syncthreads();
+    }
+}
+
+struct CvtTile { const float* src; bf16_t* dst; int ldw, ldb; };
+DI CvtTile cvt_decode(const Params& p, int layer, int t) {
     const float* win = p.w_in + (size_t)layer * 1024 * IN_DIM; const float* wout = p.w_out + (size_t)layer * 1024 * 1024;
     const float* wup = p.w_up + (size_t)layer * 1024 * FF2; const float* wdn = p.w_down + (size_t)layer * DFF * 1024; const float* wpl = p.w_pool + (size_t)layer * 4 * 128 * 256;
     bf16_t* Win = (bf16_t*)(p.ws + WS_WIN); bf16_t* Wout = (bf16_t*)(p.ws + WS_WOUT); bf16_t* Wup = (bf16_t*)(p.ws + WS_WUP); bf16_t* Wdn = (bf16_t*)(p.ws + WS_WDN); bf16_t* Wpt = (bf16_t*)(p.ws + WS_WPT);
-    for (int t = blockIdx.x; t < 4064; t += gridDim.x) {
-        if (t < 1664) { const int kt = t / 104, nt = t % 104, n0 = nt * 64; cvt_tile(win, IN_DIM, kt * 64, n0 + (n0 >= 4096 ? 16 : 0), Win, 1024, n0, tl, tid); }
-        else if (t < 1920) { const int q = t - 1664; cvt_tile(wout, 1024, (q >> 4) * 64, (q & 15) * 64, Wout, 1024, (q & 15) * 64, tl, tid); }
-        else if (t < 3328) { const int q = t - 1920, kt = q / 88, nt = q % 88; cvt_tile(wup, FF2, kt * 64, nt * 64, Wup, 1024, nt * 64, tl, tid); }
-        else if (t < 4032) { const int q = t - 3328, kt = q >> 4, nt = q & 15; cvt_tile(wdn, 1024, kt * 64, nt * 64, Wdn, DFF, nt * 64, tl, tid); }
-        else { const int q = t - 4032, g = q >> 3, kt = (q >> 2) & 1, nt = q & 3; cvt_tile(wpl + (size_t)g * 128 * 256, 256, kt * 64, nt * 64, Wpt + (size_t)g * 256 * 128, 128, nt * 64, tl, tid); }
-    }
-}
-
+    CvtTile c;
+    if (t < 1664) { const int kt = t / 104, nt = t % 104, n0 = nt * 64; c.src = win + (size_t)(kt * 64) * IN_DIM + n0 + (n0 >= 4096 ? 16 : 0); c.ldw = IN_DIM; c.dst = Win + (size_t)n0 * 1024 + kt * 64; c.ldb = 1024; }
+    else if (t < 1920) { const int q = t - 1664, kt = q >> 4, nt = q & 15; c.src = wout + (size_t)(kt * 64) * 1024 + nt * 64; c.ldw = 1024; c.dst = Wout + (size_t)(nt * 64) * 1024 + kt * 64; c.ldb = 1024; }
+    else if (t < 3328) { const int q = t - 1920, kt = q / 88, nt = q % 88; c.src = wup + (size_t)(kt * 64) * FF2 + nt * 64; c.ldw = FF2; c.dst = Wup + (size_t)(nt * 64) * 1024 + kt * 64; c.ldb = 1024; }
+    else if (t < 4032) { const int q = t - 3328, kt = q >> 4, nt = q & 15; c.src = wdn + (size_t)(kt * 64) * 1024 + nt * 64; c.ldw = 1024; c.dst = Wdn + (size_t)(nt * 64) * DFF + kt * 64; c.ldb = DFF; }
+    else { const int q = t - 4032, g = q >> 3, kt = (q >> 2) & 1, nt = q & 3; c.src = wpl + (size_t)g * 128 * 256 + (size_t)(kt * 64) * 256 + nt * 64; c.ldw = 256; c.dst = Wpt + (size_t)g * 256 * 128 + (size_t)(nt * 64) * 128 + kt * 64; c.ldb = 128; }
+    return c;
+}
+DI void convert_weights(const Params& p, int layer, unsigned char* smem, int tid, int t_begin, int t_end, int blk, int nblk) {
+    float* tl = (float*)smem;
+    const int kk = tid >> 4, c4 = (tid & 15) * 4, nn = tid >> 3, k8 = (tid & 7) * 8;
+    int t = t_begin + blk; if (t >= t_end) return;
+    CvtTile cur = cvt_decode(p, layer, t);
+    float4 v0 = *(const float4*)(cur.src + (size_t)kk * cur.ldw + c4), v1 = *(const float4*)(cur.src + (size_t)(kk + 32) * cur.ldw + c4);
+    for (;;) {
+        const int tn = t + nblk; const bool more = tn < t_end;
+        CvtTile nxt = cur; float4 n0 = v0, n1 = v1;
+        if (more) { nxt = cvt_decode(p, layer, tn); n0 = *(const float4*)(nxt.src + (size_t)kk * nxt.ldw + c4); n1 = *(const float4*)(nxt.src + (size_t)(kk + 32) * nxt.ldw + c4); }
+        tl[kk * 65 + c4 + 0] = v0.x; tl[kk * 65 + c4 + 1] = v0.y; tl[kk * 65 + c4 + 2] = v0.z; tl[kk * 65 + c4 + 3] = v0.w;
+        tl[(kk + 32) * 65 + c4 + 0] = v1.x; tl[(kk + 32) * 65 + c4 + 1] = v1.y; tl[(kk + 32) * 65 + c4 + 2] = v1.z; tl[(kk + 32) * 65 + c4 + 3] = v1.w;
+        __syncthreads();
+        { float f[8];
+#pragma unroll
+          for (int j = 0; j < 8; ++j) f[j] = tl[(k8 + j) * 65 + nn];
+          u32x4 w; w.x = pk2(f[0], f[1]); w.y = pk2(f[2], f[3]); w.z = pk2(f[4], f[5]); w.w = pk2(f[6], f[7]);
+          *(u32x4*)(cur.dst + (size_t)nn * cur.ldb + k8) = w; }
+        __syncthreads();
+        if (!more) break;
+        t = tn; cur = nxt; v0 = n0; v1 = n1;
+    }
+}
+
+DI const float* norm_src(const Params& p, bool init, int r) {
+    if (!init) return hrow(p, r);
+    if (r < MMAIN) return p.x + (size_t)r * 1024;
+    const int rm = r - MMAIN, s = rm & 63; return (rm < 128 && s >= 48) ? p.meta + (size_t)(s - 48) * 1024 : nullptr;
+}
 DI void phase_norm(const Params& p, int layer, int which, unsigned char* smem) {
     const int tid = opaque_tid(p), lane = tid & 63, wid = tid >> 6;
     float* wba = (float*)smem;
     float* BA = (float*)(p.ws + WS_BA); bf16_t* U = (bf16_t*)(p.ws + WS_U);
     if (which == 0) {
-        convert_weights(p, layer, smem, tid);
+        convert_weights(p, layer, smem, tid, 0, 1664, (int)blockIdx.x, (int)gridDim.x);
         __syncthreads();
         const float* win = p.w_in + (size_t)layer * 1024 * IN_DIM;
         for (int e = tid; e < 4096; e += 512) { const int k = e >> 2, j4 = (e & 3) * 4; *(float4*)(wba + k * 20 + j4) = *(const float4*)(win + (size_t)k * IN_DIM + 4096 + j4); }
@@ -367,13 +418,18 @@
     }
     const float* gain = (which == 0 ? p.norm_mix : p.norm_ffn) + layer * 1024;
     const bool init = (layer == 0 && which == 0);
-    for (int r = blockIdx.x * 8 + wid; r < MPAD; r += gridDim.x * 8) {
-        const float* src;
-        if (init) { if (r < MMAIN) src = p.x + (size_t)r * 1024; else { const int rm = r - MMAIN, s = rm & 63; src = (rm < 128 && s >= 48) ? p.meta + (size_t)(s - 48) * 1024 : nullptr; } }
-        else src = hrow(p, r);
+    int r = blockIdx.x * 8 + wid; const int rstep = gridDim.x * 8;
+    float nv[16];
+    { const float* s0 = r < MPAD ? norm_src(p, init, r) : nullptr;
+#pragma unroll
+      for (int i = 0; i < 16; ++i) nv[i] = s0 ? s0[lane + 64 * i] : 0.f; }
+    for (; r < MPAD; r += rstep) {
         float v[16]; float ss = 0.f;
 #pragma unroll
-        for (int i = 0; i < 16; ++i) { v[i] = src ? src[lane + 64 * i] : 0.f; ss += v[i] * v[i]; }
+        for (int i = 0; i < 16; ++i) { v[i] = nv[i]; ss += v[i] * v[i]; }
+        { const int rn = r + rstep; const float* s1 = rn < MPAD ? norm_src(p, init, rn) : nullptr;
+#pragma unroll
+          for (int i = 0; i < 16; ++i) nv[i] = s1 ? s1[lane + 64 * i] : 0.f; }
         if (init) { float* hr = hrow(p, r);
 #pragma unroll
             for (int i = 0; i < 16; ++i) hr[lane + 64 * i] = v[i]; }
@@ -423,6 +479,19 @@
         int b, c; if (cb < 256) { b = cb >> 7; c = (cb & 127) + 1; } else { b = cb - 256; c = 0; }
         const int prev_cb = (c == 0) ? -1 : (c == 1 ? 256 + b : cb - 1);
         const size_t blk = (size_t)item * 8192;
+            const int c0 = 2 * lane, r0 = 8 * wid;
+            float wq[4][2], wk[4][2], wv[4][2];
+#pragma unroll
+            for (int j = 0; j < 4; ++j)
+#pragma unroll
+                for (int e = 0; e < 2; ++e) { wq[j][e] = cw[j * 3072 + h * 128 + c0 + e]; wk[j][e] = cw[j * 3072 + 1024 + h * 128 + c0 + e]; wv[j][e] = cw[j * 3072 + 2048 + h * 128 + c0 + e]; }
+            unsigned xq[11], xk[11], xv[11];
+#pragma unroll
+            for (int i = 0; i < 11; ++i) { const int rr = r0 - 3 + i;
+                if (c == 0 && rr < 48) { xq[i] = 0u; xk[i] = 0u; xv[i] = 0u; }
+                else if (rr >= 0) { xq[i] = *(const unsigned*)(QB + blk + rr * 128 + c0); xk[i] = *(const unsigned*)(KB + blk + rr * 128 + c0); xv[i] = *(const unsigned*)(VB + blk + rr * 128 + c0); }
+                else if (prev_cb >= 0) { const bf16_t* hp = HALO + ((size_t)prev_cb * 3 + (rr + 3)) * 3072 + h * 128 + c0; xq[i] = *(const unsigned*)hp; xk[i] = *(const unsigned*)(hp + 1024); xv[i] = *(const unsigned*)(hp + 2048); }
+                else { xq[i] = 0u; xk[i] = 0u; xv[i] = 0u; } }
         if (wid == 0) {
             const int row = cb * 64 + lane;
             const float braw = BA[(size_t)row * 16 + h], araw = BA[(size_t)row * 16 + 8 + h];
@@ -439,29 +508,27 @@
         }
         __syncthreads();
         {
-            const int c0 = 2 * lane, r0 = 8 * wid;
-            float wq[4][2], wk[4][2], wv[4][2];
-#pragma unroll
-            for (int j = 0; j < 4; ++j)
-#pragma unroll
-                for (int e = 0; e < 2; ++e) { wq[j][e] = cw[j * 3072 + h * 128 + c0 + e]; wk[j][e] = cw[j * 3072 + 1024 + h * 128 + c0 + e]; wv[j][e] = cw[j * 3072 + 2048 + h * 128 + c0 + e]; }
-            unsigned xq[11], xk[11], xv[11];
-#pragma unroll
-            for (int i = 0; i < 11; ++i) { const int rr = r0 - 3 + i;
-                if (rr >= 0) { xq[i] = *(const unsigned*)(QB + blk + rr * 128 + c0); xk[i] = *(const unsigned*)(KB + blk + rr * 128 + c0); xv[i] = *(const unsigned*)(VB + blk + rr * 128 + c0); }
-                else if (prev_cb >= 0) { const bf16_t* hp = HALO + ((size_t)prev_cb * 3 + (rr + 3)) * 3072 + h * 128 + c0; xq[i] = *(const unsigned*)hp; xk[i] = *(const unsigned*)(hp + 1024); xv[i] = *(const unsigned*)(hp + 2048); }
-                else { xq[i] = 0u; xk[i] = 0u; xv[i] = 0u; } }
+            float cq[8][2], ck[8][2], cv[8][2], sq[8], sk[8];
+#pragma unroll
+            for (int i = 0; i < 8; ++i) {
+                float cq0 = 0.f, cq1 = 0.f, ck0 = 0.f, ck1 = 0.f, cv0 = 0.f, cv1 = 0.f;
+#pragma unroll
+                for (int j = 0; j < 4; ++j) { cq0 += wq[j][0] * bflo(xq[i + j]); cq1 += wq[j][1] * bfhi(xq[i + j]); ck0 += wk[j][0] * bflo(xk[i + j]); ck1 += wk[j][1] * bfhi(xk[i + j]);
+                    cv0 += wv[j][0] * bflo(xv[i + j]); cv1 += wv[j][1] * bfhi(xv[i + j]); }
+                cq[i][0] = silu(cq0); cq[i][1] = silu(cq1); ck[i][0] = silu(ck0); ck[i][1] = silu(ck1); cv[i][0] = silu(cv0); cv[i][1] = silu(cv1);
+                sq[i] = cq[i][0] * cq[i][0] + cq[i][1] * cq[i][1]; sk[i] = ck[i][0] * ck[i][0] + ck[i][1] * ck[i][1];
+            }
+#pragma unroll
+            for (int off = 32; off >= 1; off >>= 1) { float tq[8], tk[8];
+#pragma unroll
+                for (int i = 0; i < 8; ++i) { tq[i] = __shfl_xor(sq[i], off); tk[i] = __shfl_xor(sk[i], off); }
+#pragma unroll
+                for (int i = 0; i < 8; ++i) { sq[i] += tq[i]; sk[i] += tk[i]; } }
 #pragma unroll
             for (int i = 0; i < 8; ++i) {
                 const int r = r0 + i;
-                float cq0 = 0.f, cq1 = 0.f, ck0 = 0.f, ck1 = 0.f, cv0 = 0.f, cv1 = 0.f;
-#pragma unroll
-                for (int j = 0; j < 4; ++j) { cq0 += wq[j][0] * bflo(xq[i + j]); cq1 += wq[j][1] * bfhi(xq[i + j]); ck0 += wk[j][0] * bflo(xk[i + j]); ck1 += wk[j][1] * bfhi(xk[i + j]);
-                    cv0 += wv[j][0] * bflo(xv[i + j]); cv1 += wv[j][1] * bfhi(xv[i + j]); }
-                cq0 = silu(cq0); cq1 = silu(cq1); ck0 = silu(ck0); ck1 = silu(ck1); cv0 = silu(cv0); cv1 = silu(cv1);
-                const float sq = wsum(cq0 * cq0 + cq1 * cq1), sk = wsum(ck0 * ck0 + ck1 * ck1);
-                const float rq = rsqrtf(sq + 1e-6f), rk = rsqrtf(sk + 1e-6f);
-                cq0 *= rq; cq1 *= rq; ck0 *= rk; ck1 *= rk;
+                const float rq = rsqrtf(sq[i] + 1e-6f), rk = rsqrtf(sk[i] + 1e-6f);
+                const float cq0 = cq[i][0] * rq, cq1 = cq[i][1] * rq, ck0 = ck[i][0] * rk, ck1 = ck[i][1] * rk, cv0 = cv[i][0], cv1 = cv[i][1];
                 const float beta = sc[r], eg = sc[128 + r];
                 *(unsigned*)(qs + r * 136 + c0) = pk2(cq0, cq1); *(unsigned*)(ks + r * 136 + c0) = pk2(ck0, ck1);
                 vbT[(c0 + 0) * 72 + r] = f2bf(cv0 * beta); vbT[(c0 + 1) * 72 + r] = f2bf(cv1 * beta);
@@ -504,18 +571,18 @@
         __syncthreads();
         if (wid == 0) {
             float t[64]; int vz; asm volatile("v_mov_b32 %0, 0" : "=v"(vz));
-            const float* Lv = Lm + vz;
+            const float* Lv = Lm + vz; const int lz = lane + vz;
 #pragma unroll
             for (int i = 0; i < 64; ++i) {
                 float a0 = 0.f, a1 = 0.f, a2 = 0.f, a3 = 0.f;
 #pragma unroll
                 for (int s4 = 0; s4 < i; s4 += 4) { const float4 l = *(const float4*)(Lv + i * 68 + s4);
                     a0 += l.x * t[s4]; if (s4 + 1 < i) a1 += l.y * t[s4 + 1]; if (s4 + 2 < i) a2 += l.z * t[s4 + 2]; if (s4 + 3 < i) a3 += l.w * t[s4 + 3]; }
-                t[i] = ((i == lane) ? 1.f : 0.f) - ((a0 + a1) + (a2 + a3));
+                t[i] = ((i == lz) ? 1.f : 0.f) - ((a0 + a1) + (a2 + a3));
                 if ((i & 1) == 1) asm volatile("" ::: "memory");
             }
 #pragma unroll
-            for (int i = 0; i < 64; ++i) Tb[i * 72 + lane] = f2bf(t[i]);
+            for (int i = 0; i < 64; ++i) Tb[i * 72 + lz] = f2bf(t[i]);
         } else {
             { int lz = lane; asm volatile("" : "+v"(lz)); q4 = lz >> 4; l16 = lz & 15; }
             for (int f = wid - 1; f < 32; f += 7) {
@@ -622,8 +689,8 @@
 #undef SC_SB
 }
 #define SC_BAR() do { asm volatile("s_waitcnt lgkmcnt(0)" ::: "memory"); __builtin_amdgcn_s_barrier(); asm volatile("" ::: "memory"); } while (0)
-DI void phase_scan(const Params& p, unsigned char* smem) {
-    if (blockIdx.x >= 128) return;
+DI void phase_scan(const Params& p, int layer, unsigned char* smem) {
+    if (blockIdx.x >= 128) { convert_weights(p, layer, smem, opaque_tid(p), 1664, 4064, (int)blockIdx.x - 128, (int)gridDim.x - 128); return; }
     const int tid = opaque_tid(p), lane = tid & 63, wid = __builtin_amdgcn_readfirstlane(tid >> 6), q4 = lane >> 4, l16 = lane & 15;
     const int bx = blockIdx.x & 7, by = blockIdx.x >> 3, nt = by & 7, g = bx + 8 * (by >> 3), b = g >> 3, h = g & 7;
     constexpr int BUFB = 59904;
@@ -799,8 +866,8 @@
     if (threadIdx.x < 4) xst[threadIdx.x] = 0u;
     __syncthreads();
     const XcdBarrier xbar = xcd_barrier_post((unsigned*)(p0.ws + WS_BAR), xst, t0);
-    bool first_seam = true;
-#define GSYNC() do { if (first_seam) { grid.sync(); first_seam = false; } else xcd_barrier(xbar, (p.wid0 == 0) && (__builtin_amdgcn_mbcnt_hi(~0u, __builtin_amdgcn_mbcnt_lo(~0u, 0u)) == 0u)); } while (0)
+    grid.sync();
+#define GSYNC() do { xcd_barrier(xbar, (p.wid0 == 0) && (lane_id_fresh() == 0)); } while (0)
 #define FRESH() do { size_t z_ = 0; asm volatile("" : "+s"(z_)); p.ws = p0.ws + z_; p.out = p0.out + z_; } while (0)
 #define WSP(off) ((bf16_t*)(p.ws + (off)))
 #pragma unroll 1
@@ -810,48 +877,83 @@
         FRESH(); phase_norm(p, layer, 0, smem); GSYNC();
 #endif
         FRESH();
-        { pg8::Gemm g{WSP(WS_U), WSP(WS_WIN), MPAD, 3072, 1024, 1024, 1024}; pg8::StaticOrder S; S.init(MPAD, 3072, G, c); EpiQKV E{WSP(WS_QB), WSP(WS_HALO)}; pg8::gemm_phase<EpiQKV, pg8::StaticOrder>(lds, g, S, E, opaque_tid(p)); }
-        GSYNC();
+        { pg8::Gemm g{WSP(WS_U), WSP(WS_WIN), MMAIN, 3072, 1024, 1024, 1024}; pg8::StaticOrder S; S.init(MMAIN, 3072, G, c); EpiQKV E{WSP(WS_QB), WSP(WS_HALO)}; pg8::gemm_phase<EpiQKV, pg8::StaticOrder>(lds, g, S, E, opaque_tid(p));
+          meta_gemm(smem, WSP(WS_U), 1024, WSP(WS_WIN), 1024, 1024, 48, MstQKV{WSP(WS_QB), WSP(WS_HALO)}, opaque_tid(p)); }
+        GSYNC();
+#if PROBE == 11 || PROBE == 1
+        FRESH();
+        { pg8::Gemm g{WSP(WS_U), WSP(WS_WIN), MMAIN, 3072, 1024, 1024, 1024}; pg8::StaticOrder S; S.init(MMAIN, 3072, G, c); EpiQKV E{WSP(WS_QB), WSP(WS_HALO)}; pg8::gemm_phase<EpiQKV, pg8::StaticOrder>(lds, g, S, E, opaque_tid(p));
+          meta_gemm(smem, WSP(WS_U), 1024, WSP(WS_WIN), 1024, 1024, 48, MstQKV{WSP(WS_QB), WSP(WS_HALO)}, opaque_tid(p)); }
+        GSYNC();
+#endif
         FRESH(); phase_p3(p, layer, smem); GSYNC();
 #if PROBE == 2
         FRESH();
-        { pg8::Gemm g{WSP(WS_U), WSP(WS_WIN), MPAD, 3072, 1024, 1024, 1024}; pg8::StaticOrder S; S.init(MPAD, 3072, G, c); EpiQKV E{WSP(WS_QB), WSP(WS_HALO)}; pg8::gemm_phase<EpiQKV, pg8::StaticOrder>(lds, g, S, E, opaque_tid(p)); }
+        { pg8::Gemm g{WSP(WS_U), WSP(WS_WIN), MMAIN, 3072, 1024, 1024, 1024}; pg8::StaticOrder S; S.init(MMAIN, 3072, G, c); EpiQKV E{WSP(WS_QB), WSP(WS_HALO)}; pg8::gemm_phase<EpiQKV, pg8::StaticOrder>(lds, g, S, E, opaque_tid(p));
+          meta_gemm(smem, WSP(WS_U), 1024, WSP(WS_WIN), 1024, 1024, 48, MstQKV{WSP(WS_QB), WSP(WS_HALO)}, opaque_tid(p)); }
         GSYNC();
         FRESH(); phase_p3(p, layer, smem); GSYNC();
 #endif
-        FRESH(); phase_scan(p, smem); GSYNC();
+        FRESH(); phase_scan(p, layer, smem); GSYNC();
 #if PROBE == 3
-        FRESH(); phase_scan(p, smem); GSYNC();
-#endif
-        FRESH();
-        { pg8::Gemm g{WSP(WS_U), WSP(WS_WIN) + (size_t)3072 * 1024, MPAD, 3584, 1024, 1024, 1024}; pg8::StaticOrder S; S.init(MPAD, 3584, G, c); EpiZPG E{WSP(WS_QB)}; pg8::gemm_phase<EpiZPG, pg8::StaticOrder>(lds, g, S, E, opaque_tid(p)); }
-        GSYNC();
+        FRESH(); phase_scan(p, layer, smem); GSYNC();
+#endif
+        FRESH();
+        { pg8::Gemm g{WSP(WS_U), WSP(WS_WIN) + (size_t)3072 * 1024, MMAIN, 3584, 1024, 1024, 1024}; pg8::StaticOrder S; S.init(MMAIN, 3584, G, c); EpiZPG E{WSP(WS_QB)}; pg8::gemm_phase<EpiZPG, pg8::StaticOrder>(lds, g, S, E, opaque_tid(p));
+          meta_gemm(smem, WSP(WS_U), 1024, WSP(WS_WIN) + (size_t)3072 * 1024, 1024, 1024, 56, MstZPG{WSP(WS_QB)}, opaque_tid(p)); }
+        GSYNC();
+#if PROBE == 11 || PROBE == 9
+        FRESH();
+        { pg8::Gemm g{WSP(WS_U), WSP(WS_WIN) + (size_t)3072 * 1024, MMAIN, 3584, 1024, 1024, 1024}; pg8::StaticOrder S; S.init(MMAIN, 3584, G, c); EpiZPG E{WSP(WS_QB)}; pg8::gemm_phase<EpiZPG, pg8::StaticOrder>(lds, g, S, E, opaque_tid(p));
+          meta_gemm(smem, WSP(WS_U), 1024, WSP(WS_WIN) + (size_t)3072 * 1024, 1024, 1024, 56, MstZPG{WSP(WS_QB)}, opaque_tid(p)); }
+        GSYNC();
+#endif
         FRESH(); phase_combine(p, layer, smem); GSYNC();
 #if PROBE == 4
         FRESH(); phase_combine(p, layer, smem); GSYNC();
 #endif
         FRESH();
-        { pg8::Gemm g{WSP(WS_KTB), WSP(WS_WOUT), MPAD, 1024, 1024, 1024, 1024}; pg8::StaticOrder S; S.init(MPAD, 1024, G, c); EpiRes E{p.out, (float*)(p.ws + WS_HM)}; pg8::gemm_phase<EpiRes, pg8::StaticOrder>(lds, g, S, E, opaque_tid(p)); }
-        GSYNC();
+        { pg8::Gemm g{WSP(WS_KTB), WSP(WS_WOUT), MMAIN, 1024, 1024, 1024, 1024}; pg8::StaticOrder S; S.init(MMAIN, 1024, G, c); EpiRes E{p.out, (float*)(p.ws + WS_HM), 1.0f}; pg8::gemm_phase<EpiRes, pg8::StaticOrder>(lds, g, S, E, opaque_tid(p));
+          meta_gemm(smem, WSP(WS_KTB), 1024, WSP(WS_WOUT), 1024, 1024, 16, MstRes{(float*)(p.ws + WS_HM)}, opaque_tid(p)); }
+        GSYNC();
+#if PROBE == 11 || PROBE == 12
+        FRESH();
+        { pg8::Gemm g{WSP(WS_KTB), WSP(WS_WOUT), MMAIN, 1024, 1024, 1024, 1024}; pg8::StaticOrder S; S.init(MMAIN, 1024, G, c); EpiRes E{p.out, (float*)(p.ws + WS_HM), 0.0f}; pg8::gemm_phase<EpiRes, pg8::StaticOrder>(lds, g, S, E, opaque_tid(p));
+           }
+        GSYNC();
+#endif
         FRESH(); phase_norm(p, layer, 1, smem); GSYNC();
-        FRESH();
-        { pg8::Gemm g{WSP(WS_U), WSP(WS_WUP), MPAD, FF2, 1024, 1024, 1024}; pg8::StaticOrder S; S.init(MPAD, FF2, G, c); EpiHid E{WSP(WS_QB), WSP(WS_HALO)}; pg8::gemm_phase<EpiHid, pg8::StaticOrder>(lds, g, S, E, opaque_tid(p)); }
+#if PROBE == 10
+        FRESH(); phase_norm(p, layer, 1, smem); GSYNC();
+#endif
+        FRESH();
+        { pg8::Gemm g{WSP(WS_U), WSP(WS_WUP), MMAIN, FF2, 1024, 1024, 1024}; pg8::StaticOrder S; S.init(MMAIN, FF2, G, c); EpiHid E{WSP(WS_QB), WSP(WS_HALO)}; pg8::gemm_phase<EpiHid, pg8::StaticOrder>(lds, g, S, E, opaque_tid(p));
+          meta_gemm(smem, WSP(WS_U), 1024, WSP(WS_WUP), 1024, 1024, 88, MstHid{WSP(WS_QB), WSP(WS_HALO)}, opaque_tid(p)); }
         GSYNC();
 #if PROBE == 7
         FRESH();
-        { pg8::Gemm g{WSP(WS_U), WSP(WS_WUP), MPAD, FF2, 1024, 1024, 1024}; pg8::StaticOrder S; S.init(MPAD, FF2, G, c); EpiHid E{WSP(WS_QB), WSP(WS_HALO)}; pg8::gemm_phase<EpiHid, pg8::StaticOrder>(lds, g, S, E, opaque_tid(p)); }
+        { pg8::Gemm g{WSP(WS_U), WSP(WS_WUP), MMAIN, FF2, 1024, 1024, 1024}; pg8::StaticOrder S; S.init(MMAIN, FF2, G, c); EpiHid E{WSP(WS_QB), WSP(WS_HALO)}; pg8::gemm_phase<EpiHid, pg8::StaticOrder>(lds, g, S, E, opaque_tid(p));
+          meta_gemm(smem, WSP(WS_U), 1024, WSP(WS_WUP), 1024, 1024, 88, MstHid{WSP(WS_QB), WSP(WS_HALO)}, opaque_tid(p)); }
         GSYNC();
 #endif
         FRESH(); phase_convact(p, layer); GSYNC();
 #if PROBE == 5
         FRESH();
-        { pg8::Gemm g{WSP(WS_U), WSP(WS_WUP), MPAD, FF2, 1024, 1024, 1024}; pg8::StaticOrder S; S.init(MPAD, FF2, G, c); EpiHid E{WSP(WS_QB), WSP(WS_HALO)}; pg8::gemm_phase<EpiHid, pg8::StaticOrder>(lds, g, S, E, opaque_tid(p)); }
+        { pg8::Gemm g{WSP(WS_U), WSP(WS_WUP), MMAIN, FF2, 1024, 1024, 1024}; pg8::StaticOrder S; S.init(MMAIN, FF2, G, c); EpiHid E{WSP(WS_QB), WSP(WS_HALO)}; pg8::gemm_phase<EpiHid, pg8::StaticOrder>(lds, g, S, E, opaque_tid(p));
+          meta_gemm(smem, WSP(WS_U), 1024, WSP(WS_WUP), 1024, 1024, 88, MstHid{WSP(WS_QB), WSP(WS_HALO)}, opaque_tid(p)); }
         GSYNC();
         FRESH(); phase_convact(p, layer); GSYNC();
 #endif
         FRESH();
-        { pg8::Gemm g{WSP(WS_QB), WSP(WS_WDN), MPAD, 1024, DFF, FF2, DFF}; pg8::StaticOrder S; S.init(MPAD, 1024, G, c); EpiRes E{p.out, (float*)(p.ws + WS_HM)}; pg8::gemm_phase<EpiRes, pg8::StaticOrder>(lds, g, S, E, opaque_tid(p)); }
-        GSYNC();
+        { pg8::Gemm g{WSP(WS_QB), WSP(WS_WDN), MMAIN, 1024, DFF, FF2, DFF}; pg8::StaticOrder S; S.init(MMAIN, 1024, G, c); EpiRes E{p.out, (float*)(p.ws + WS_HM), 1.0f}; pg8::gemm_phase<EpiRes, pg8::StaticOrder>(lds, g, S, E, opaque_tid(p));
+          meta_gemm(smem, WSP(WS_QB), FF2, WSP(WS_WDN), DFF, DFF, 16, MstRes{(float*)(p.ws + WS_HM)}, opaque_tid(p)); }
+        GSYNC();
+#if PROBE == 11 || PROBE == 13
+        FRESH();
+        { pg8::Gemm g{WSP(WS_QB), WSP(WS_WDN), MMAIN, 1024, DFF, FF2, DFF}; pg8::StaticOrder S; S.init(MMAIN, 1024, G, c); EpiRes E{p.out, (float*)(p.ws + WS_HM), 0.0f}; pg8::gemm_phase<EpiRes, pg8::StaticOrder>(lds, g, S, E, opaque_tid(p));
+           }
+        GSYNC();
+#endif
     }
 #if PROBE == 8
     for (int i = 0; i < 20; ++i) GSYNC();
```

After: 2.482 ms. -7.0%, faster.
